# Performance work log

Measured on AMD Instinct MI355X. Metric: run time of the kernel, lower is better.

Reference implementation:

```python
import math
import jax, jax.numpy as jnp
from jax import lax
import numpy as np


D_MODEL = 1024
BATCH = 2
SEQ = 8192
DEPTH = 2

N_META = 16
CHUNK = 128
PAD = CHUNK
ROPE_THETA = 10000.0
EPS = 1e-6
LB_FLOOR = 1e-30
RET_HEADS = 4
RET_DK = 128
RET_DV = 256
HG_HEADS = 8
HG_DK = 128
HG_DV = 128
DA_HEADS = 8
DA_DH = 64
DA_DV = 2 * DA_DH
N_BRANCH = 3
BRANCH_WIDTH = 1024
D_FF = 2816
CONV_W = 3
Q_BLOCK = 128
MASK_VALUE = -1e30
RET_QK_W = RET_HEADS * RET_DK
RET_V_W = RET_HEADS * RET_DV
HG_K_W = HG_HEADS * HG_DK
HG_V_W = HG_HEADS * HG_DV
DA_QK_W = DA_HEADS * 2 * DA_DH
DA_V_W = DA_HEADS * DA_DV
IN_SPLITS = (RET_QK_W, RET_QK_W, RET_V_W, RET_V_W, HG_K_W, HG_K_W, HG_V_W, HG_V_W, DA_QK_W, DA_QK_W, DA_V_W, N_BRANCH * D_MODEL)
IN_WIDTH = sum(IN_SPLITS)
F32 = jnp.float32


def _rms(x):
    xf = x.astype(F32)
    return xf * lax.rsqrt(jnp.mean(xf * xf, axis=-1, keepdims=True) + EPS)


def rms_norm(x, g):
    return (_rms(x) * g.astype(F32)).astype(x.dtype)


def rope(x, pos):
    d = x.shape[-1]
    inv = ROPE_THETA ** (-jnp.arange(0, d, 2, dtype=F32) / d)
    ang = pos.astype(F32)[:, None] * inv[None, :]
    cos = jnp.cos(ang)[None, :, None, :]
    sin = jnp.sin(ang)[None, :, None, :]
    x1, x2 = jnp.split(x, 2, axis=-1)
    return jnp.concatenate([x1 * cos - x2 * sin, x2 * cos + x1 * sin], axis=-1)


def to_chunks(x):
    b, l = x.shape[:2]
    return jnp.swapaxes(x.reshape((b, l // CHUNK, CHUNK) + x.shape[2:]), 0, 1)


def from_chunks(x):
    n, b = x.shape[:2]
    return jnp.swapaxes(x, 0, 1).reshape((b, n * CHUNK) + x.shape[3:])


def retention(q, k, v, gate, valid, pos):
    b = q.shape[0]
    q = rope(q, pos)
    k = jnp.where(valid[None, :, None, None], rope(k, pos) * RET_DK ** -0.5, 0.0)
    log_g = jnp.log1p(-jnp.exp2(-5.0 - jnp.arange(RET_HEADS, dtype=F32)))
    idx = jnp.arange(CHUNK, dtype=F32)
    gap = idx[:, None] - idx[None, :]
    intra = jnp.where(gap >= 0, jnp.exp(log_g[:, None, None] * jnp.maximum(gap, 0.0)), 0.0)
    q_dec = jnp.exp(log_g[:, None] * (idx[None, :] + 1.0))
    k_dec = jnp.exp(log_g[:, None] * (CHUNK - 1.0 - idx[None, :]))
    c_dec = jnp.exp(log_g * CHUNK)[None, :, None, None]

    def step(state, xs):
        qc, kc, vc = xs
        s = jnp.einsum('bqhd,bkhd->bhqk', qc, kc) * intra[None]
        o = jnp.einsum('bhqk,bkhe->bqhe', s, vc) + jnp.einsum('bqhd,hq,bhde->bqhe', qc, q_dec, state)
        state = c_dec * state + jnp.einsum('bkhd,hk,bkhe->bhde', kc, k_dec, vc)
        return state, o

    s0 = jnp.zeros((b, RET_HEADS, RET_DK, RET_DV), F32)
    _, o = lax.scan(step, s0, (to_chunks(q), to_chunks(k), to_chunks(v)))
    o = _rms(from_chunks(o)) * jax.nn.silu(gate)
    return o.reshape(b, -1, RET_V_W)


def hgrn2(q, f_logit, inp, gate, lb, valid):
    b = q.shape[0]
    lbh = lb.reshape(HG_HEADS, HG_DK)
    log_f = jnp.logaddexp(jnp.log(jnp.maximum(lbh, LB_FLOOR)), jnp.log1p(-lbh) + jax.nn.log_sigmoid(f_logit))
    k = (1.0 - lbh) * jax.nn.sigmoid(-f_logit)
    v = jnp.where(valid[None, :, None, None], inp, 0.0)
    causal = jnp.tril(jnp.ones((CHUNK, CHUNK), bool))[None, :, :, None, None]

    def step(state, xs):
        qc, kc, vc, lfc = xs
        cb = jnp.cumsum(lfc, axis=1)
        rel = cb[:, :, None] - cb[:, None, :]
        dec = jnp.where(causal, jnp.exp(jnp.where(causal, rel, 0.0)), 0.0)
        a = jnp.einsum('bqhd,bkhd,bqkhd->bhqk', qc, kc, dec)
        o = jnp.einsum('bhqk,bkhe->bqhe', a, vc) + jnp.einsum('bqhd,bhde->bqhe', qc * jnp.exp(cb), state)
        c_end = cb[:, -1]
        state = jnp.exp(c_end)[..., None] * state + jnp.einsum('bkhd,bkhe->bhde', kc * jnp.exp(c_end[:, None] - cb), vc)
        return state, o

    s0 = jnp.zeros((b, HG_HEADS, HG_DK, HG_DV), F32)
    _, o = lax.scan(step, s0, (to_chunks(q), to_chunks(k), to_chunks(v), to_chunks(log_f)))
    o = _rms(from_chunks(o)) * jax.nn.silu(gate)
    return o.reshape(b, -1, HG_V_W)


def diff_attention(q, k, v, lam_p, subln_g, lambda_init, valid, pos):
    b, l = q.shape[:2]
    lp = lam_p.astype(F32)
    lam = jnp.exp(jnp.sum(lp[0] * lp[1])) - jnp.exp(jnp.sum(lp[2] * lp[3])) + lambda_init
    q = rope(q.reshape(b, l, 2 * DA_HEADS, DA_DH), pos).reshape(b, l, DA_HEADS, 2, DA_DH) * DA_DH ** -0.5
    k = rope(k.reshape(b, l, 2 * DA_HEADS, DA_DH), pos).reshape(b, l, DA_HEADS, 2, DA_DH)
    n_blk = l // Q_BLOCK
    q_blocks = jnp.swapaxes(q.reshape(b, n_blk, Q_BLOCK, DA_HEADS, 2, DA_DH), 0, 1)
    key_pos = jnp.arange(l)

    def block(args):
        qb, bi = args
        s = jnp.einsum('bqhmd,bkhmd->bhmqk', qb, k)
        q_pos = bi * Q_BLOCK + jnp.arange(Q_BLOCK)
        allowed = (key_pos[None, :] <= q_pos[:, None]) & valid[None, :]
        p = jax.nn.softmax(jnp.where(allowed, s, MASK_VALUE), axis=-1)
        w = p[:, :, 0] - lam * p[:, :, 1]
        return jnp.einsum('bhqk,bkhe->bqhe', w, v)

    o = lax.map(block, (q_blocks, jnp.arange(n_blk)))
    o = jnp.swapaxes(o, 0, 1).reshape(b, l, DA_HEADS, DA_DV)
    o = _rms(o) * subln_g.astype(F32) * (1.0 - lambda_init)
    return o.reshape(b, l, DA_V_W)


def mixer(hn, w_in, w_branch, w_out, lb, lam_p, subln_g, lambda_init, valid, pos):
    b, l, _ = hn.shape
    proj = (hn @ w_in).astype(F32)
    offs = [int(o) for o in np.cumsum(IN_SPLITS)[:-1]]
    rq, rk, rv, rg, hq, hf, hi, hg, dq, dk, dv, mg = jnp.split(proj, offs, axis=-1)
    o_ret = retention(rq.reshape(b, l, RET_HEADS, RET_DK), rk.reshape(b, l, RET_HEADS, RET_DK),
                      rv.reshape(b, l, RET_HEADS, RET_DV), rg.reshape(b, l, RET_HEADS, RET_DV), valid, pos)
    o_hg = hgrn2(hq.reshape(b, l, HG_HEADS, HG_DK), hf.reshape(b, l, HG_HEADS, HG_DK),
                 hi.reshape(b, l, HG_HEADS, HG_DV), hg.reshape(b, l, HG_HEADS, HG_DV), lb, valid)
    o_da = diff_attention(dq.reshape(b, l, DA_HEADS, 2, DA_DH), dk.reshape(b, l, DA_HEADS, 2, DA_DH),
                          dv.reshape(b, l, DA_HEADS, DA_DV), lam_p, subln_g, lambda_init, valid, pos)
    branches = jnp.stack([o_ret, o_hg, o_da], axis=2)
    y_b = jnp.einsum('blnc,ncd->blnd', branches, w_branch.astype(F32))
    gates = jax.nn.sigmoid(mg.reshape(b, l, N_BRANCH, D_MODEL))
    y = jnp.sum(gates * y_b, axis=2)
    return y.astype(hn.dtype) @ w_out


def conv_ffn(hn, w_ffn_in, conv_w, conv_b, w_ffn_out, valid):
    l = hn.shape[1]
    u = jnp.where(valid[None, :, None], hn @ w_ffn_in, 0.0)
    up = jnp.pad(u, ((0, 0), (CONV_W - 1, 0), (0, 0)))
    c = conv_b + sum(conv_w[j] * up[:, j:j + l] for j in range(CONV_W))
    gate, val = jnp.split(c, 2, axis=-1)
    return (jax.nn.silu(gate) * val) @ w_ffn_out


def setup_inputs(seed: int = 0) -> dict:
    key = jax.random.key(seed)
    ks = jax.random.split(key, 16)

    def nrm(k, shape, scale):
        return jax.random.normal(k, shape, F32) * scale

    return {
        'x': nrm(ks[0], (BATCH, SEQ, D_MODEL), 1.0),
        'meta': nrm(ks[1], (N_META, D_MODEL), 1.0),
        'norm_mix_g': 1.0 + nrm(ks[2], (DEPTH, D_MODEL), 0.02),
        'w_in': nrm(ks[3], (DEPTH, D_MODEL, IN_WIDTH), D_MODEL ** -0.5),
        'w_branch': nrm(ks[4], (DEPTH, N_BRANCH, BRANCH_WIDTH, D_MODEL), BRANCH_WIDTH ** -0.5),
        'w_out': nrm(ks[5], (DEPTH, D_MODEL, D_MODEL), D_MODEL ** -0.5),
        'hg_lb': nrm(ks[6], (DEPTH, HG_K_W), 0.1),
        'da_lambda': nrm(ks[7], (DEPTH, 4, DA_DH), 0.1),
        'da_subln_g': 1.0 + nrm(ks[8], (DEPTH, DA_DV), 0.02),
        'norm_ffn_g': 1.0 + nrm(ks[9], (DEPTH, D_MODEL), 0.02),
        'w_ffn_in': nrm(ks[10], (DEPTH, D_MODEL, 2 * D_FF), D_MODEL ** -0.5),
        'ffn_conv_w': nrm(ks[11], (DEPTH, CONV_W, 2 * D_FF), CONV_W ** -0.5),
        'ffn_conv_b': nrm(ks[12], (DEPTH, 2 * D_FF), 0.01),
        'w_ffn_out': nrm(ks[13], (DEPTH, D_FF, D_MODEL), D_FF ** -0.5),
        'norm_final_g': 1.0 + nrm(ks[14], (D_MODEL,), 0.02),
    }


def reference(x, meta, norm_mix_g, w_in, w_branch, w_out, hg_lb, da_lambda, da_subln_g,
              norm_ffn_g, w_ffn_in, ffn_conv_w, ffn_conv_b, w_ffn_out, norm_final_g):
    b, s, d = x.shape
    l = PAD + s
    h = jnp.concatenate([jnp.zeros((b, PAD - N_META, d), x.dtype),
                         jnp.broadcast_to(meta[None].astype(x.dtype), (b, N_META, d)), x], axis=1)
    t = jnp.arange(l)
    valid = t >= PAD - N_META
    pos = t - (PAD - N_META)
    lb_soft = jax.nn.softmax(hg_lb.astype(F32), axis=0)
    lbs = jnp.cumsum(lb_soft, axis=0) - lb_soft[0]
    for li in range(DEPTH):
        lambda_init = 0.8 - 0.6 * math.exp(-0.3 * li)
        h = h + mixer(rms_norm(h, norm_mix_g[li]), w_in[li], w_branch[li], w_out[li], lbs[li],
                      da_lambda[li], da_subln_g[li], lambda_init, valid, pos)
        h = h + conv_ffn(rms_norm(h, norm_ffn_g[li]), w_ffn_in[li], ffn_conv_w[li], ffn_conv_b[li],
                         w_ffn_out[li], valid)
    h = rms_norm(h, norm_final_g)
    return h[:, PAD:]
```

## Files before the change

kernel.hip:

```cpp
#include <hip/hip_runtime.h>
#include <hip/hip_cooperative_groups.h>
#include <cstdio>
#include <cstdint>
namespace cg = cooperative_groups;

typedef unsigned short bf16_t;
typedef __attribute__((ext_vector_type(8))) short bf16x8;
typedef __attribute__((ext_vector_type(4))) short bf16x4;
typedef __attribute__((ext_vector_type(4))) float f32x4;
typedef __attribute__((ext_vector_type(4))) unsigned u32x4;

#define DEV __device__ __forceinline__
#define MFMA(a, b, c) __builtin_amdgcn_mfma_f32_16x16x32_bf16(a, b, c, 0, 0, 0)

constexpr int LT = 8320;
constexpr int NCH = 65;
constexpr int NTHR = 512;
constexpr int LDS_BYTES = 144 * 1024;
constexpr int INW = 13312;
constexpr int DFF = 2816;

constexpr size_t SZ_ACT = (size_t)LT * 1024 * 2;
constexpr size_t OFF_WIN = 0;
constexpr size_t OFF_WB = OFF_WIN + (size_t)INW * 1024 * 2;
constexpr size_t OFF_WO = OFF_WB + (size_t)3 * 1024 * 1024 * 2;
constexpr size_t OFF_WFI = OFF_WO + (size_t)1024 * 1024 * 2;
constexpr size_t OFF_WFO = OFF_WFI + (size_t)5632 * 1024 * 2;
constexpr size_t OFF_H = OFF_WFO + (size_t)1024 * 2816 * 2;
constexpr size_t OFF_HN = OFF_H + (size_t)2 * 128 * 1024 * 4;
constexpr size_t OFF_R128 = OFF_HN + SZ_ACT;
constexpr size_t OFF_R64 = OFF_R128 + (size_t)LT * 64 * 8;
constexpr size_t OFF_CTR = OFF_R64 + (size_t)LT * 32 * 8;
constexpr size_t OFF_XBAR = OFF_CTR + 256;
constexpr size_t XBAR_BYTES = 3456 * 4;
constexpr size_t OFF_ARENA = OFF_XBAR + XBAR_BYTES;
constexpr size_t OFF_RQ = OFF_ARENA;
constexpr size_t OFF_RK = OFF_RQ + SZ_ACT / 2;
constexpr size_t OFF_RKT = OFF_RK + SZ_ACT / 2;
constexpr size_t OFF_RVT = OFF_RKT + SZ_ACT / 2;
constexpr size_t OFF_HQ = OFF_RVT + SZ_ACT;
constexpr size_t OFF_HK = OFF_HQ + SZ_ACT;
constexpr size_t OFF_HCB = OFF_HK + SZ_ACT;
constexpr size_t OFF_HKET = OFF_HCB + 2 * SZ_ACT;
constexpr size_t OFF_HVT = OFF_HKET + SZ_ACT;
constexpr size_t OFF_DQ = OFF_HVT + SZ_ACT;
constexpr size_t OFF_DK = OFF_DQ + SZ_ACT;
constexpr size_t OFF_DVT = OFF_DK + SZ_ACT;
constexpr size_t OFF_ORET = OFF_DVT + SZ_ACT;
constexpr size_t OFF_OHG = OFF_ORET + SZ_ACT;
constexpr size_t OFF_STR = OFF_OHG + SZ_ACT;
constexpr size_t OFF_STH = OFF_STR + SZ_ACT;
constexpr size_t OFF_HDEC = OFF_STH + SZ_ACT;
constexpr size_t OFF_END = OFF_HDEC + (size_t)65 * 1024 * 4;
constexpr size_t OFF_G = OFF_RQ;
constexpr size_t OFF_Y = OFF_HK;
constexpr size_t OFF_ODA = OFF_HKET;
constexpr size_t OFF_U = OFF_ARENA;
constexpr size_t OFF_GF = OFF_U + (size_t)LT * 5632 * 2;

struct Params {
  const float* in[15];
  float* out;
  unsigned char* ws;
};

DEV int get_tid() { int t = threadIdx.x; asm volatile("" : "+v"(t)); return t; }
DEV int get_bid() { int b = blockIdx.x; asm volatile("" : "+s"(b)); return b; }
DEV float* hrow(const Params& p, int b, int t) {
  return (t < 128) ? (float*)(p.ws + OFF_H) + (size_t)(b * 128 + t) * 1024 : p.out + ((size_t)b * 8192 + (t - 128)) * 1024;
}
typedef __bf16 hwbf16x2 __attribute__((ext_vector_type(2)));
typedef float hwf32x2 __attribute__((ext_vector_type(2)));
DEV unsigned pack2(float a, float b) {
  hwf32x2 f = {a, b};
  hwbf16x2 h = __builtin_convertvector(f, hwbf16x2);
  return __builtin_bit_cast(unsigned, h);
}
DEV bf16_t f2bf(float f) { return (bf16_t)(pack2(f, f) & 0xffffu); }
DEV float bf2f(bf16_t h) { return __uint_as_float(((unsigned)h) << 16); }
DEV uint2 pack4(f32x4 v) { uint2 r; r.x = pack2(v[0], v[1]); r.y = pack2(v[2], v[3]); return r; }
DEV float silu_f(float x) { return x / (1.f + __expf(-x)); }
DEV float sigmoid_f(float x) { return 1.f / (1.f + __expf(-x)); }
DEV float ex2(float x) { return __builtin_amdgcn_exp2f(x); }
DEV bf16x8 ldfrag(const bf16_t* base, int stride, int row, int k) {
  return *(const bf16x8*)(base + row * stride + k);
}

template <int BN, bool TRANS>
DEV void gemm_compute(f32x4 (&acc)[2][BN / 32], const bf16_t* as, const bf16_t* bs) {
  constexpr int NJ = BN / 32, LS = 72;
#pragma unroll
  for (int ks = 0; ks < 2; ks++) {
    bf16x8 a0 = *(const bf16x8*)(as + ks * 32);
    bf16x8 a1 = *(const bf16x8*)(as + 16 * LS + ks * 32);
#pragma unroll
    for (int j = 0; j < NJ; j++) {
      bf16x8 bb = *(const bf16x8*)(bs + j * 16 * LS + ks * 32);
      if (TRANS) {
        acc[0][j] = MFMA(a0, bb, acc[0][j]);
        acc[1][j] = MFMA(a1, bb, acc[1][j]);
      } else {
        acc[0][j] = MFMA(bb, a0, acc[0][j]);
        acc[1][j] = MFMA(bb, a1, acc[1][j]);
      }
    }
  }
}

template <int BN, bool TRANS>
DEV void gemm_acc(f32x4 (&acc)[2][BN / 32], const bf16_t* __restrict__ A, int lda,
                  const bf16_t* __restrict__ Bt, int ldb, int K, bf16_t* lds) {
  constexpr int LS = 72, A_SZ = 128 * LS, B_SZ = BN * LS, NB = BN / 64;
  const int tid = get_tid(), lane = tid & 63, wave = tid >> 6, wm = wave >> 1, wn = wave & 1;
  const int lr = lane & 15, lg = lane >> 4;
  bf16_t* As = lds;
  bf16_t* Bs = lds + 2 * A_SZ;
  const int crow = tid >> 3, ckc = (tid & 7) * 8;
  const bf16_t* ga = A + (size_t)crow * lda + ckc;
  const bf16_t* gb = Bt + (size_t)crow * ldb + ckc;
  u32x4 ra0, ra1, rb0, rb1, rb2, rb3;
#define GLOAD(k0)                                                        \
  ra0 = *(const u32x4*)(ga + (k0));                                      \
  ra1 = *(const u32x4*)(ga + (size_t)64 * lda + (k0));                   \
  rb0 = *(const u32x4*)(gb + (k0));                                      \
  rb1 = *(const u32x4*)(gb + (size_t)64 * ldb + (k0));                   \
  if (NB == 4) {                                                         \
    rb2 = *(const u32x4*)(gb + (size_t)128 * ldb + (k0));                \
    rb3 = *(const u32x4*)(gb + (size_t)192 * ldb + (k0));                \
  }
#define LSTORE(buf)                                                      \
  *(u32x4*)(As + (buf) * A_SZ + crow * LS + ckc) = ra0;                  \
  *(u32x4*)(As + (buf) * A_SZ + (crow + 64) * LS + ckc) = ra1;           \
  *(u32x4*)(Bs + (buf) * B_SZ + crow * LS + ckc) = rb0;                  \
  *(u32x4*)(Bs + (buf) * B_SZ + (crow + 64) * LS + ckc) = rb1;           \
  if (NB == 4) {                                                         \
    *(u32x4*)(Bs + (buf) * B_SZ + (crow + 128) * LS + ckc) = rb2;        \
    *(u32x4*)(Bs + (buf) * B_SZ + (crow + 192) * LS + ckc) = rb3;        \
  }
  const int nk = K / 64;
  const int aoff = (wm * 32 + lr) * LS + lg * 8;
  const int boff = (wn * (BN / 2) + lr) * LS + lg * 8;
  GLOAD(0)
  __syncthreads();
  LSTORE(0)
  GLOAD(64)
  __syncthreads();
  for (int kt = 0; kt < nk; kt++) {
    const int cur = kt & 1;
    LSTORE(cur ^ 1)
    {
      const int kn = (kt + 2 < nk) ? kt + 2 : nk - 1;
      GLOAD(kn * 64)
    }
    gemm_compute<BN, TRANS>(acc, As + cur * A_SZ + aoff, Bs + cur * B_SZ + boff);
    __syncthreads();
  }
#undef GLOAD
#undef LSTORE
}

DEV void gemm256_compute(f32x4 (&acc)[4][8], const bf16_t* as, const bf16_t* bs) {
  constexpr int LS = 72;
#pragma unroll
  for (int ks = 0; ks < 2; ks++) {
    bf16x8 a[4];
#pragma unroll
    for (int i = 0; i < 4; i++) a[i] = *(const bf16x8*)(as + i * 16 * LS + ks * 32);
#pragma unroll
    for (int j = 0; j < 8; j++) {
      bf16x8 bb = *(const bf16x8*)(bs + j * 16 * LS + ks * 32);
#pragma unroll
      for (int i = 0; i < 4; i++) acc[i][j] = MFMA(bb, a[i], acc[i][j]);
    }
  }
}

DEV void gemm256_acc(f32x4 (&acc)[4][8], const bf16_t* __restrict__ A, int lda, int m_valid,
                     const bf16_t* __restrict__ Bt, int ldb, int K, bf16_t* lds) {
  constexpr int LS = 72, T_SZ = 256 * LS;
  const int tid = get_tid(), lane = tid & 63, wave = tid >> 6, wm = wave >> 1, wn = wave & 1;
  const int lr = lane & 15, lg = lane >> 4;
  bf16_t* As = lds;
  bf16_t* Bs = lds + 2 * T_SZ;
  const int crow = tid >> 3, ckc = (tid & 7) * 8;
  const bf16_t* ga0 = A + (size_t)min(crow, m_valid - 1) * lda + ckc;
  const bf16_t* ga1 = A + (size_t)min(crow + 64, m_valid - 1) * lda + ckc;
  const bf16_t* ga2 = A + (size_t)min(crow + 128, m_valid - 1) * lda + ckc;
  const bf16_t* ga3 = A + (size_t)min(crow + 192, m_valid - 1) * lda + ckc;
  const bf16_t* gb = Bt + (size_t)crow * ldb + ckc;
  u32x4 ra0, ra1, ra2, ra3, rb0, rb1, rb2, rb3;
#define GLOAD(k0)                                                        \
  ra0 = *(const u32x4*)(ga0 + (k0));                                     \
  ra1 = *(const u32x4*)(ga1 + (k0));                                     \
  ra2 = *(const u32x4*)(ga2 + (k0));                                     \
  ra3 = *(const u32x4*)(ga3 + (k0));                                     \
  rb0 = *(const u32x4*)(gb + (k0));                                      \
  rb1 = *(const u32x4*)(gb + (size_t)64 * ldb + (k0));                   \
  rb2 = *(const u32x4*)(gb + (size_t)128 * ldb + (k0));                  \
  rb3 = *(const u32x4*)(gb + (size_t)192 * ldb + (k0));
#define LSTORE(buf)                                                      \
  *(u32x4*)(As + (buf) * T_SZ + crow * LS + ckc) = ra0;                  \
  *(u32x4*)(As + (buf) * T_SZ + (crow + 64) * LS + ckc) = ra1;           \
  *(u32x4*)(As + (buf) * T_SZ + (crow + 128) * LS + ckc) = ra2;          \
  *(u32x4*)(As + (buf) * T_SZ + (crow + 192) * LS + ckc) = ra3;          \
  *(u32x4*)(Bs + (buf) * T_SZ + crow * LS + ckc) = rb0;                  \
  *(u32x4*)(Bs + (buf) * T_SZ + (crow + 64) * LS + ckc) = rb1;           \
  *(u32x4*)(Bs + (buf) * T_SZ + (crow + 128) * LS + ckc) = rb2;          \
  *(u32x4*)(Bs + (buf) * T_SZ + (crow + 192) * LS + ckc) = rb3;
  const int nk = K / 64;
  const int aoff = (wm * 64 + lr) * LS + lg * 8;
  const int boff = (wn * 128 + lr) * LS + lg * 8;
  GLOAD(0)
  __syncthreads();
  LSTORE(0)
  GLOAD(64)
  __syncthreads();
  for (int kt = 0; kt < nk; kt++) {
    const int cur = kt & 1;
    LSTORE(cur ^ 1)
    {
      const int kn = (kt + 2 < nk) ? kt + 2 : nk - 1;
      GLOAD(kn * 64)
    }
    gemm256_compute(acc, As + cur * T_SZ + aoff, Bs + cur * T_SZ + boff);
    __syncthreads();
  }
#undef GLOAD
#undef LSTORE
}

DEV void tconv_tile(const float* __restrict__ src, int K, int N, bf16_t* __restrict__ dst, int tk, int tn, float* tile) {
  const int tid = get_tid();
  const int r = tid >> 4, c4 = (tid & 15) * 4;
#pragma unroll
  for (int i = 0; i < 2; i++) {
    const int rr = r + i * 32;
    float4 v = *(const float4*)(src + (size_t)(tk * 64 + rr) * N + tn * 64 + c4);
    tile[rr * 65 + c4 + 0] = v.x; tile[rr * 65 + c4 + 1] = v.y; tile[rr * 65 + c4 + 2] = v.z; tile[rr * 65 + c4 + 3] = v.w;
  }
  __syncthreads();
  const int n = tid >> 3, k8 = (tid & 7) * 8;
  uint4 o;
  o.x = pack2(tile[(k8 + 0) * 65 + n], tile[(k8 + 1) * 65 + n]);
  o.y = pack2(tile[(k8 + 2) * 65 + n], tile[(k8 + 3) * 65 + n]);
  o.z = pack2(tile[(k8 + 4) * 65 + n], tile[(k8 + 5) * 65 + n]);
  o.w = pack2(tile[(k8 + 6) * 65 + n], tile[(k8 + 7) * 65 + n]);
  *(uint4*)(dst + (size_t)(tn * 64 + n) * K + tk * 64 + k8) = o;
  __syncthreads();
}

DEV void phase_convert(const Params& p, int layer, unsigned char* lds) {
  unsigned char* ws = p.ws;
  float* tile = (float*)lds;
  for (int item = get_bid(); item < 6464; item += gridDim.x) {
    const float* src; bf16_t* dst; int K, N, idx;
    if (item < 3328) { idx = item; src = p.in[3] + (size_t)layer * 1024 * INW; K = 1024; N = INW; dst = (bf16_t*)(ws + OFF_WIN); }
    else if (item < 3328 + 768) { idx = item - 3328; int br = idx >> 8; idx &= 255; src = p.in[4] + ((size_t)layer * 3 + br) * 1024 * 1024; K = 1024; N = 1024; dst = (bf16_t*)(ws + OFF_WB) + (size_t)br * 1024 * 1024; }
    else if (item < 3328 + 1024) { idx = item - 4096; src = p.in[5] + (size_t)layer * 1024 * 1024; K = 1024; N = 1024; dst = (bf16_t*)(ws + OFF_WO); }
    else if (item < 4352 + 1408) { idx = item - 4352; src = p.in[10] + (size_t)layer * 1024 * 5632; K = 1024; N = 5632; dst = (bf16_t*)(ws + OFF_WFI); }
    else { idx = item - 5760; src = p.in[13] + (size_t)layer * 2816 * 1024; K = 2816; N = 1024; dst = (bf16_t*)(ws + OFF_WFO); }
    const int ntn = N / 64;
    tconv_tile(src, K, N, dst, idx / ntn, idx % ntn, tile);
  }
}

DEV void phase_init(const Params& p) {
  unsigned char* ws = p.ws;
  const int gt = get_bid() * NTHR + get_tid(), gs = gridDim.x * NTHR;
  for (int idx = gt; idx < 2 * LT * 256; idx += gs) {
    const int row = idx >> 8, c4 = (idx & 255) * 4;
    const int b = row / LT, t = row - b * LT;
    float4 v;
    if (t < 112) v = make_float4(0.f, 0.f, 0.f, 0.f);
    else if (t < 128) v = *(const float4*)(p.in[1] + (size_t)(t - 112) * 1024 + c4);
    else v = *(const float4*)(p.in[0] + ((size_t)b * 8192 + (t - 128)) * 1024 + c4);
    *(float4*)(hrow(p, b, t) + c4) = v;
  }
  float2* R128 = (float2*)(ws + OFF_R128);
  float2* R64 = (float2*)(ws + OFF_R64);
  for (int idx = gt; idx < LT * 96; idx += gs) {
    const int t = idx / 96, f = idx - t * 96;
    float inv;
    if (f < 64) inv = powf(10000.f, -(float)(2 * f) / 128.f);
    else inv = powf(10000.f, -(float)(2 * (f - 64)) / 64.f);
    const float ang = (float)(t - 112) * inv;
    const double ad = (double)ang;
    const double n = rint(ad * 0.15915494309189535);
    const float rr = (float)(ad - n * 6.283185307179586);
    float2 cs; cs.x = __cosf(rr); cs.y = __sinf(rr);
    if (f < 64) R128[(size_t)t * 64 + f] = cs; else R64[(size_t)t * 32 + (f - 64)] = cs;
  }
}

DEV void phase_norm(const Params& p, int b, const float* __restrict__ g, bf16_t* __restrict__ dst) {
  const int lane = get_tid() & 63, wave = get_tid() >> 6;
  for (int row = get_bid() * 8 + wave; row < LT; row += gridDim.x * 8) {
    const float* src = hrow(p, b, row);
    float4 v[4]; float ss = 0.f;
#pragma unroll
    for (int k = 0; k < 4; k++) { v[k] = *(const float4*)(src + k * 256 + lane * 4); ss += v[k].x * v[k].x + v[k].y * v[k].y + v[k].z * v[k].z + v[k].w * v[k].w; }
#pragma unroll
    for (int o = 1; o < 64; o <<= 1) ss += __shfl_xor(ss, o);
    const float rs = rsqrtf(ss * (1.f / 1024.f) + 1e-6f);
#pragma unroll
    for (int k = 0; k < 4; k++) {
      float4 gg = *(const float4*)(g + k * 256 + lane * 4);
      uint2 o; o.x = pack2(v[k].x * rs * gg.x, v[k].y * rs * gg.y); o.y = pack2(v[k].z * rs * gg.z, v[k].w * rs * gg.w);
      *(uint2*)(dst + (size_t)row * 1024 + k * 256 + lane * 4) = o;
    }
  }
}

DEV void phase_final(const Params& p) {
  const float* g = p.in[14];
  const int lane = get_tid() & 63, wave = get_tid() >> 6;
  for (int row = get_bid() * 8 + wave; row < 2 * 8192; row += gridDim.x * 8) {
    const float* src = p.out + (size_t)row * 1024;
    float4 v[4]; float ss = 0.f;
#pragma unroll
    for (int k = 0; k < 4; k++) { v[k] = *(const float4*)(src + k * 256 + lane * 4); ss += v[k].x * v[k].x + v[k].y * v[k].y + v[k].z * v[k].z + v[k].w * v[k].w; }
#pragma unroll
    for (int o = 1; o < 64; o <<= 1) ss += __shfl_xor(ss, o);
    const float rs = rsqrtf(ss * (1.f / 1024.f) + 1e-6f);
#pragma unroll
    for (int k = 0; k < 4; k++) {
      float4 gg = *(const float4*)(g + k * 256 + lane * 4);
      float4 o = make_float4(v[k].x * rs * gg.x, v[k].y * rs * gg.y, v[k].z * rs * gg.z, v[k].w * rs * gg.w);
      *(float4*)(p.out + (size_t)row * 1024 + k * 256 + lane * 4) = o;
    }
  }
}

DEV void tile_map(int it, int MT, int NG, int& mt, int& nt) {
  const int ng = it / (MT * NG), rem = it - ng * (MT * NG);
  mt = rem / NG; nt = ng * NG + (rem - mt * NG);
}
DEV int vblock() { const int b = get_bid(), G = (int)gridDim.x; return ((G & 7) == 0) ? (b & 7) * (G >> 3) + (b >> 3) : b; }

DEV void phase_projA(const Params& p, int layer, unsigned char* ldsraw) {
  unsigned char* ws = p.ws;
  bf16_t* lds = (bf16_t*)ldsraw;
  const bf16_t* HN = (const bf16_t*)(ws + OFF_HN);
  const bf16_t* WIN = (const bf16_t*)(ws + OFF_WIN);
  const float2* R128 = (const float2*)(ws + OFF_R128);
  const float2* R64 = (const float2*)(ws + OFF_R64);
  for (int item = vblock(); item < 65 * 32; item += gridDim.x) {
    int nt, mt; tile_map(item, 65, 4, mt, nt);
    int n0, seg, segstart;
    if (nt < 8) { n0 = nt * 256; seg = nt < 2 ? 0 : (nt < 4 ? 1 : 2); segstart = seg == 0 ? 0 : (seg == 1 ? 512 : 1024); }
    else if (nt < 20) { n0 = 3072 + (nt - 8) * 256; seg = 3 + (nt - 8) / 4; segstart = 3072 + (seg - 3) * 1024; }
    else { n0 = 7168 + (nt - 20) * 256; seg = 6 + (nt - 20) / 4; segstart = 7168 + (seg - 6) * 1024; }
    const bf16_t* A = HN + (size_t)mt * 128 * 1024;
    const bf16_t* Bt = WIN + (size_t)n0 * 1024;
    f32x4 acc[2][8];
#pragma unroll
    for (int i = 0; i < 2; i++)
#pragma unroll
      for (int j = 0; j < 8; j++) acc[i][j] = (f32x4){0.f, 0.f, 0.f, 0.f};
    if (seg == 0 || seg == 3 || seg == 6 || seg == 7) {
      gemm_acc<256, false>(acc, A, 1024, Bt, 1024, 1024, lds);
      const int tid = get_tid(), lane = tid & 63, wave = tid >> 6, wm = wave >> 1, wn = wave & 1; const int lr = lane & 15, lg = lane >> 4; (void)tid; (void)lane; (void)wm; (void)wn; (void)lr; (void)lg;
      const int cw = (n0 - segstart) + wn * 128;
      bf16_t* dstb; int ld;
      if (seg == 0) { dstb = (bf16_t*)(ws + OFF_RQ); ld = 512; }
      else if (seg == 3) { dstb = (bf16_t*)(ws + OFF_HQ); ld = 1024; }
      else if (seg == 6) { dstb = (bf16_t*)(ws + OFF_DQ); ld = 1024; }
      else { dstb = (bf16_t*)(ws + OFF_DK); ld = 1024; }
#pragma unroll
      for (int i = 0; i < 2; i++) {
        const int t = mt * 128 + wm * 32 + i * 16 + lr;
        if (seg == 0) {
          const float2* tab = R128 + (size_t)t * 64;
#pragma unroll
          for (int j = 0; j < 4; j++)
#pragma unroll
            for (int r = 0; r < 4; r++) {
              float2 cs = tab[j * 16 + lg * 4 + r];
              float x1 = acc[i][j][r], x2 = acc[i][j + 4][r];
              acc[i][j][r] = x1 * cs.x - x2 * cs.y;
              acc[i][j + 4][r] = x2 * cs.x + x1 * cs.y;
            }
        } else if (seg == 6 || seg == 7) {
          const float2* tab = R64 + (size_t)t * 32;
          const float sc = (seg == 6) ? (0.125f * 1.4426950408889634f) : 1.f;
#pragma unroll
          for (int jq = 0; jq < 4; jq++) {
            const int j = (jq & 1) + (jq >> 1) * 4;
#pragma unroll
            for (int r = 0; r < 4; r++) {
              float2 cs = tab[(jq & 1) * 16 + lg * 4 + r];
              float x1 = acc[i][j][r], x2 = acc[i][j + 2][r];
              acc[i][j][r] = (x1 * cs.x - x2 * cs.y) * sc;
              acc[i][j + 2][r] = (x2 * cs.x + x1 * cs.y) * sc;
            }
          }
        }
        bf16_t* dst = dstb + (size_t)t * ld + cw;
#pragma unroll
        for (int j = 0; j < 8; j++) *(uint2*)(dst + j * 16 + lg * 4) = pack4(acc[i][j]);
      }
    } else {
      gemm_acc<256, true>(acc, A, 1024, Bt, 1024, 1024, lds);
      const int tid = get_tid(), lane = tid & 63, wave = tid >> 6, wm = wave >> 1, wn = wave & 1; const int lr = lane & 15, lg = lane >> 4; (void)tid; (void)lane; (void)wm; (void)wn; (void)lr; (void)lg;
      const int cw = (n0 - segstart) + wn * 128;
      if (seg == 1) {
        bf16_t* RK = (bf16_t*)(ws + OFF_RK);
        bf16_t* RKT = (bf16_t*)(ws + OFF_RKT);
        const int h = cw >> 7;
        const float l2g = log2f(1.f - ex2(-5.f - (float)h));
#pragma unroll
        for (int i = 0; i < 2; i++) {
          const int mb = wm * 32 + i * 16 + lg * 4;
#pragma unroll
          for (int j = 0; j < 4; j++)
#pragma unroll
            for (int r = 0; r < 4; r++) {
              const int t = mt * 128 + mb + r;
              float2 cs = R128[(size_t)t * 64 + j * 16 + lr];
              const float sc = (t >= 112) ? 0.08838834764831845f : 0.f;
              float x1 = acc[i][j][r], x2 = acc[i][j + 4][r];
              acc[i][j][r] = (x1 * cs.x - x2 * cs.y) * sc;
              acc[i][j + 4][r] = (x2 * cs.x + x1 * cs.y) * sc;
            }
#pragma unroll
          for (int j = 0; j < 8; j++) {
            const int col = cw + j * 16 + lr;
            f32x4 kd;
#pragma unroll
            for (int r = 0; r < 4; r++) {
              const int t = mt * 128 + mb + r;
              RK[(size_t)t * 512 + col] = f2bf(acc[i][j][r]);
              kd[r] = acc[i][j][r] * ex2(l2g * (float)(127 - (mb + r)));
            }
            *(uint2*)(RKT + (size_t)col * LT + mt * 128 + mb) = pack4(kd);
          }
        }
      } else if (seg == 2 || seg == 5 || seg == 8) {
        bf16_t* dT = (bf16_t*)(ws + (seg == 2 ? OFF_RVT : (seg == 5 ? OFF_HVT : OFF_DVT)));
#pragma unroll
        for (int i = 0; i < 2; i++) {
          const int mb = wm * 32 + i * 16 + lg * 4;
#pragma unroll
          for (int j = 0; j < 8; j++) {
            const int col = cw + j * 16 + lr;
            f32x4 v = acc[i][j];
            if (seg == 5) {
#pragma unroll
              for (int r = 0; r < 4; r++) if (mt * 128 + mb + r < 112) v[r] = 0.f;
            }
            *(uint2*)(dT + (size_t)col * LT + mt * 128 + mb) = pack4(v);
          }
        }
      } else {
        float* Lf = (float*)ldsraw;
        float* HCB = (float*)(ws + OFF_HCB);
        bf16_t* HK = (bf16_t*)(ws + OFF_HK);
        bf16_t* HKET = (bf16_t*)(ws + OFF_HKET);
        float* HDEC = (float*)(ws + OFF_HDEC);
        const float* lbp = p.in[6];
#pragma unroll
        for (int j = 0; j < 8; j++) {
          const int col = cw + j * 16 + lr;
          float lb = 0.f;
          if (layer == 1) lb = 1.f / (1.f + __expf(lbp[col] - lbp[1024 + col]));
#pragma unroll
          for (int i = 0; i < 2; i++)
#pragma unroll
            for (int r = 0; r < 4; r++) {
              const int m = wm * 32 + i * 16 + lg * 4 + r;
              const float z = acc[i][j][r];
              const float kk = (1.f - lb) / (1.f + __expf(z));
              const float lf = fmaxf(log1pf(-kk), -69.0776f);
              acc[i][j][r] = kk;
              Lf[m * 260 + wn * 128 + j * 16 + lr] = lf;
            }
        }
        __syncthreads();
        {
          const int colL = tid & 255, half = tid >> 8;
          float run = 0.f;
          for (int rr = 0; rr < 64; rr++) {
            float* q = &Lf[(half * 64 + rr) * 260 + colL];
            run += *q; *q = run;
          }
        }
        __syncthreads();
#pragma unroll
        for (int j = 0; j < 8; j++) {
          const int colL = wn * 128 + j * 16 + lr;
          const int col = cw + j * 16 + lr;
          const float ft = Lf[63 * 260 + colL];
          const float cend = Lf[127 * 260 + colL] + ft;
#pragma unroll
          for (int i = 0; i < 2; i++) {
            const int mb = wm * 32 + i * 16 + lg * 4;
            f32x4 ke;
#pragma unroll
            for (int r = 0; r < 4; r++) {
              const int m = mb + r;
              const int t = mt * 128 + m;
              const float cb = Lf[m * 260 + colL] + (m >= 64 ? ft : 0.f);
              HCB[(size_t)t * 1024 + col] = cb;
              HK[(size_t)t * 1024 + col] = f2bf(acc[i][j][r]);
              ke[r] = acc[i][j][r] * __expf(cend - cb);
              if (m == 127) HDEC[mt * 1024 + col] = __expf(cend);
            }
            *(uint2*)(HKET + (size_t)col * LT + mt * 128 + mb) = pack4(ke);
          }
        }
        __syncthreads();
      }
    }
  }
}

DEV void phase_U(const Params& p, unsigned char* ldsraw) {
  unsigned char* ws = p.ws;
  bf16_t* lds = (bf16_t*)ldsraw;
  for (int item = get_bid(); item < 1040; item += gridDim.x) {
    const bf16_t *A, *Bt; bf16_t* dst;
    if (item < 520) {
      const int h = item & 3, rest = item >> 2, mh = rest & 1, c = rest >> 1;
      A = (const bf16_t*)(ws + OFF_RVT) + (size_t)(h * 256 + mh * 128) * LT + c * 128;
      Bt = (const bf16_t*)(ws + OFF_RKT) + (size_t)(h * 128) * LT + c * 128;
      dst = (bf16_t*)(ws + OFF_STR) + ((size_t)(h * 65 + c) * 256 + mh * 128) * 128;
    } else {
      const int it = item - 520, h = it & 7, c = it >> 3;
      A = (const bf16_t*)(ws + OFF_HVT) + (size_t)(h * 128) * LT + c * 128;
      Bt = (const bf16_t*)(ws + OFF_HKET) + (size_t)(h * 128) * LT + c * 128;
      dst = (bf16_t*)(ws + OFF_STH) + ((size_t)(h * 65 + c) * 128) * 128;
    }
    f32x4 acc[2][4];
#pragma unroll
    for (int i = 0; i < 2; i++)
#pragma unroll
      for (int j = 0; j < 4; j++) acc[i][j] = (f32x4){0.f, 0.f, 0.f, 0.f};
    gemm_acc<128, false>(acc, A, LT, Bt, LT, 128, lds);
      const int tid = get_tid(), lane = tid & 63, wave = tid >> 6, wm = wave >> 1, wn = wave & 1; const int lr = lane & 15, lg = lane >> 4; (void)tid; (void)lane; (void)wm; (void)wn; (void)lr; (void)lg;
#pragma unroll
    for (int i = 0; i < 2; i++)
#pragma unroll
      for (int j = 0; j < 4; j++)
        *(uint2*)(dst + (size_t)(wm * 32 + i * 16 + lr) * 128 + wn * 64 + j * 16 + lg * 4) = pack4(acc[i][j]);
  }
}

DEV void phase_scan(const Params& p) {
  unsigned char* ws = p.ws;
  const float* HDEC = (const float*)(ws + OFF_HDEC);
  for (int task = get_bid() * NTHR + get_tid(); task < 65536; task += gridDim.x * NTHR) {
    bf16_t* base; size_t stride; int h, d4; bool hg;
    float dec0 = 0.f;
    if (task < 32768) {
      const int v = task; d4 = (v & 31) * 4; const int e = (v >> 5) & 255; h = v >> 13; hg = false;
      base = (bf16_t*)(ws + OFF_STR) + ((size_t)(h * 65) * 256 + e) * 128 + d4; stride = 256 * 128;
      dec0 = ex2(128.f * log2f(1.f - ex2(-5.f - (float)h)));
    } else {
      const int v = task - 32768; d4 = (v & 31) * 4; const int e = (v >> 5) & 127; h = v >> 12; hg = true;
      base = (bf16_t*)(ws + OFF_STH) + ((size_t)(h * 65) * 128 + e) * 128 + d4; stride = 128 * 128;
    }
    float c0 = 0.f, c1 = 0.f, c2 = 0.f, c3 = 0.f;
    for (int cg0 = 0; cg0 < 65; cg0 += 13) {
      uint2 u[13]; float4 dc[13];
#pragma unroll
      for (int k = 0; k < 13; k++) {
        u[k] = *(const uint2*)(base + (size_t)(cg0 + k) * stride);
        if (hg) dc[k] = *(const float4*)(HDEC + (size_t)(cg0 + k) * 1024 + h * 128 + d4);
        else dc[k] = make_float4(dec0, dec0, dec0, dec0);
      }
#pragma unroll
      for (int k = 0; k < 13; k++) {
        uint2 o; o.x = pack2(c0, c1); o.y = pack2(c2, c3);
        *(uint2*)(base + (size_t)(cg0 + k) * stride) = o;
        c0 = dc[k].x * c0 + bf2f((bf16_t)(u[k].x & 0xffff));
        c1 = dc[k].y * c1 + bf2f((bf16_t)(u[k].x >> 16));
        c2 = dc[k].z * c2 + bf2f((bf16_t)(u[k].y & 0xffff));
        c3 = dc[k].w * c3 + bf2f((bf16_t)(u[k].y >> 16));
      }
    }
  }
}

DEV void attn_item(const Params& p, int layer, int h, int qb, float lam, bf16_t* lds) {
  unsigned char* ws = p.ws;
  const bf16_t* DQ = (const bf16_t*)(ws + OFF_DQ);
  bf16_t* ODA = (bf16_t*)(ws + OFF_ODA);
  const bf16_t* DK = (const bf16_t*)(ws + OFF_DK);
  const bf16_t* DVT = (const bf16_t*)(ws + OFF_DVT);
  constexpr int PS = 136, XS = 132;
  constexpr int TS = 128 * PS;
  bf16_t* KV = lds;
  float* X = (float*)lds;
  const int tid = get_tid(), lane = tid & 63, wave = tid >> 6;
  const int lr = lane & 15, lg = lane >> 4;
  const int grp = wave >> 2, wq = wave & 3;
  const int t0 = qb * 128;
  const int lrow = tid >> 4, lc8 = (tid & 15) * 8;
  const bf16_t* gq = DQ + (size_t)(t0 + wq * 32 + lr) * 1024 + h * 128 + grp * 64 + lg * 8;
  const bf16x8 a00 = *(const bf16x8*)(gq);
  const bf16x8 a01 = *(const bf16x8*)(gq + 32);
  const bf16x8 a10 = *(const bf16x8*)(gq + (size_t)16 * 1024);
  const bf16x8 a11 = *(const bf16x8*)(gq + (size_t)16 * 1024 + 32);
  f32x4 o[2][8];
#pragma unroll
  for (int i = 0; i < 2; i++)
#pragma unroll
    for (int j = 0; j < 8; j++) o[i][j] = (f32x4){0.f, 0.f, 0.f, 0.f};
  float mrun0 = -1e30f, mrun1 = -1e30f, lrun0 = 0.f, lrun1 = 0.f;
  u32x4 rk0, rk1, rk2, rk3, rv0, rv1, rv2, rv3;
  const unsigned ko = (unsigned)(lrow * 1024 + h * 128 + lc8);
  const unsigned vo = (unsigned)((h * 128 + lrow) * LT + lc8);
#define ALOAD(kbn)                                                              \
  rk0 = *(const u32x4*)(DK + (ko + (unsigned)(kbn) * 131072u));                 \
  rk1 = *(const u32x4*)(DK + (ko + (unsigned)(kbn) * 131072u + 32768u));        \
  rk2 = *(const u32x4*)(DK + (ko + (unsigned)(kbn) * 131072u + 65536u));        \
  rk3 = *(const u32x4*)(DK + (ko + (unsigned)(kbn) * 131072u + 98304u));        \
  rv0 = *(const u32x4*)(DVT + (vo + (unsigned)(kbn) * 128u));                   \
  rv1 = *(const u32x4*)(DVT + (vo + (unsigned)(kbn) * 128u + 32u * LT));        \
  rv2 = *(const u32x4*)(DVT + (vo + (unsigned)(kbn) * 128u + 64u * LT));        \
  rv3 = *(const u32x4*)(DVT + (vo + (unsigned)(kbn) * 128u + 96u * LT));
#define ASTORE(sp)                                                              \
  *(u32x4*)((sp)) = rk0;                                                        \
  *(u32x4*)((sp) + 32 * PS) = rk1;                                              \
  *(u32x4*)((sp) + 64 * PS) = rk2;                                              \
  *(u32x4*)((sp) + 96 * PS) = rk3;                                              \
  *(u32x4*)((sp) + 2 * TS) = rv0;                                               \
  *(u32x4*)((sp) + 2 * TS + 32 * PS) = rv1;                                     \
  *(u32x4*)((sp) + 2 * TS + 64 * PS) = rv2;                                     \
  *(u32x4*)((sp) + 2 * TS + 96 * PS) = rv3;
  ALOAD(0)
  const int qrow0 = t0 + wq * 32 + lr;
  __syncthreads();
  ASTORE(KV + lrow * PS + lc8)
  {
    const int kb1 = qb > 0 ? 1 : 0;
    ALOAD(kb1)
  }
  __syncthreads();
  for (int kb = 0; kb <= qb; kb++) {
    const int cur = kb & 1;
    const bf16_t* kp = KV + cur * TS + lr * PS + grp * 64 + lg * 8;
    const bf16_t* vq = KV + 2 * TS + cur * TS + lr * PS + lg * 4;
    {
      bf16_t* sp = KV + (cur ^ 1) * TS + lrow * PS + lc8;
      ASTORE(sp)
    }
    __builtin_amdgcn_sched_barrier(0);
    f32x4 s[2][8];
    {
#pragma unroll
      for (int j = 0; j < 8; j++) {
        const bf16x8 kf0 = *(const bf16x8*)(kp + j * 16 * PS);
        const bf16x8 kf1 = *(const bf16x8*)(kp + j * 16 * PS + 32);
        s[0][j] = MFMA(kf0, a00, ((f32x4){0.f, 0.f, 0.f, 0.f}));
        s[1][j] = MFMA(kf0, a10, ((f32x4){0.f, 0.f, 0.f, 0.f}));
        s[0][j] = MFMA(kf1, a01, s[0][j]);
        s[1][j] = MFMA(kf1, a11, s[1][j]);
      }
    }
    __builtin_amdgcn_sched_barrier(0);
    {
      const int kbn = (kb + 2 <= qb) ? kb + 2 : qb;
      ALOAD(kbn)
    }
    __builtin_amdgcn_sched_barrier(0);
    if (kb == qb || kb == 0) {
#pragma unroll
      for (int i = 0; i < 2; i++)
#pragma unroll
        for (int j = 0; j < 8; j++)
#pragma unroll
          for (int r = 0; r < 4; r++) {
            const int key = kb * 128 + j * 16 + lg * 4 + r;
            if (key > qrow0 + 16 * i || key < 112) s[i][j][r] = -1e30f;
          }
    }
    float al[2];
#pragma unroll
    for (int i = 0; i < 2; i++) {
      float mx = -1e30f;
#pragma unroll
      for (int j = 0; j < 8; j++)
#pragma unroll
        for (int r = 0; r < 4; r++) mx = fmaxf(mx, s[i][j][r]);
      mx = fmaxf(mx, __shfl_xor(mx, 16));
      mx = fmaxf(mx, __shfl_xor(mx, 32));
      const float mold = i == 0 ? mrun0 : mrun1;
      const float mnew = fmaxf(mold, mx);
      al[i] = ex2(mold - mnew);
      float ps = 0.f;
#pragma unroll
      for (int j = 0; j < 8; j++)
#pragma unroll
        for (int r = 0; r < 4; r++) { const float pv = ex2(s[i][j][r] - mnew); s[i][j][r] = pv; ps += pv; }
      if (i == 0) { mrun0 = mnew; lrun0 = lrun0 * al[0] + ps; } else { mrun1 = mnew; lrun1 = lrun1 * al[1] + ps; }
    }
    if (__builtin_amdgcn_ballot_w64(al[0] != 1.f || al[1] != 1.f) != 0ull) {
#pragma unroll
      for (int i = 0; i < 2; i++) {
        float ao[4];
#pragma unroll
        for (int r = 0; r < 4; r++) ao[r] = __shfl(al[i], lg * 4 + r);
#pragma unroll
        for (int je = 0; je < 8; je++)
#pragma unroll
          for (int r = 0; r < 4; r++) o[i][je][r] *= ao[r];
      }
    }
#pragma unroll
    for (int ks = 0; ks < 4; ks++) {
      union { u32x4 u; bf16x8 v; } pf0, pf1;
      pf0.u[0] = pack2(s[0][2 * ks][0], s[0][2 * ks][1]);
      pf0.u[1] = pack2(s[0][2 * ks][2], s[0][2 * ks][3]);
      pf0.u[2] = pack2(s[0][2 * ks + 1][0], s[0][2 * ks + 1][1]);
      pf0.u[3] = pack2(s[0][2 * ks + 1][2], s[0][2 * ks + 1][3]);
      pf1.u[0] = pack2(s[1][2 * ks][0], s[1][2 * ks][1]);
      pf1.u[1] = pack2(s[1][2 * ks][2], s[1][2 * ks][3]);
      pf1.u[2] = pack2(s[1][2 * ks + 1][0], s[1][2 * ks + 1][1]);
      pf1.u[3] = pack2(s[1][2 * ks + 1][2], s[1][2 * ks + 1][3]);
#pragma unroll
      for (int je = 0; je < 8; je++) {
        const bf16_t* vp = vq + je * 16 * PS + ks * 32;
        union { uint2 u[2]; bf16x8 v; } vf;
        vf.u[0] = *(const uint2*)vp;
        vf.u[1] = *(const uint2*)(vp + 16);
        o[0][je] = MFMA(pf0.v, vf.v, o[0][je]);
        o[1][je] = MFMA(pf1.v, vf.v, o[1][je]);
      }
    }
    __builtin_amdgcn_sched_barrier(0);
    __syncthreads();
  }
#undef ASTORE
#undef ALOAD
#pragma unroll
  for (int i = 0; i < 2; i++) {
    float l = i == 0 ? lrun0 : lrun1;
    l += __shfl_xor(l, 16);
    l += __shfl_xor(l, 32);
    const float inv = l > 0.f ? 1.f / l : 0.f;
#pragma unroll
    for (int r = 0; r < 4; r++) {
      const float ir = __shfl(inv, lg * 4 + r);
#pragma unroll
      for (int je = 0; je < 8; je++) o[i][je][r] *= ir;
    }
  }
  __syncthreads();
  if (grp == 1) {
#pragma unroll
    for (int i = 0; i < 2; i++)
#pragma unroll
      for (int je = 0; je < 8; je++)
#pragma unroll
        for (int r = 0; r < 4; r++) X[(wq * 32 + i * 16 + lg * 4 + r) * XS + je * 16 + lr] = o[i][je][r];
  }
  __syncthreads();
  if (grp == 0) {
    int ly = layer; asm volatile("" : "+s"(ly));
    const float li = (ly == 0) ? 0.2f : 0.35550906759f;
    const float* sg = p.in[8] + ly * 128;
#pragma unroll
    for (int i = 0; i < 2; i++) {
      float ss[4] = {0.f, 0.f, 0.f, 0.f};
#pragma unroll
      for (int je = 0; je < 8; je++)
#pragma unroll
        for (int r = 0; r < 4; r++) {
          const float v = o[i][je][r] - lam * X[(wq * 32 + i * 16 + lg * 4 + r) * XS + je * 16 + lr];
          o[i][je][r] = v; ss[r] += v * v;
        }
#pragma unroll
      for (int r = 0; r < 4; r++) {
        float s2 = ss[r];
        s2 += __shfl_xor(s2, 1); s2 += __shfl_xor(s2, 2); s2 += __shfl_xor(s2, 4); s2 += __shfl_xor(s2, 8);
        ss[r] = rsqrtf(s2 * (1.f / 128.f) + 1e-6f) * (1.f - li);
      }
#pragma unroll
      for (int je = 0; je < 8; je++) {
        const float g = sg[je * 16 + lr];
#pragma unroll
        for (int r = 0; r < 4; r++)
          ODA[(size_t)(t0 + wq * 32 + i * 16 + lg * 4 + r) * 1024 + h * 128 + je * 16 + lr] = f2bf(o[i][je][r] * ss[r] * g);
      }
    }
  }
}

DEV void ret_item(const Params& p, int h, int c, bf16_t* lds) {
  unsigned char* ws = p.ws;
  const bf16_t* RQ = (const bf16_t*)(ws + OFF_RQ);
  const bf16_t* RK = (const bf16_t*)(ws + OFF_RK);
  const bf16_t* RVT = (const bf16_t*)(ws + OFF_RVT);
  const bf16_t* STR = (const bf16_t*)(ws + OFF_STR);
  bf16_t* ORET = (bf16_t*)(ws + OFF_ORET);
  constexpr int PS = 136;
  bf16_t* Qs = lds;
  bf16_t* Ks = lds + 128 * PS;
  bf16_t* Big = lds + 2 * 128 * PS;
  float* RED = (float*)(lds + 2 * 128 * PS + 256 * PS);
  const int tid = get_tid(), lane = tid & 63, wave = tid >> 6, wm = wave >> 1, wn = wave & 1;
  const int lr = lane & 15, lg = lane >> 4;
  const int t0 = c * 128;
  const int lrow = tid >> 4, lc8 = (tid & 15) * 8;
  const float l2g = log2f(1.f - ex2(-5.f - (float)h));
#pragma unroll
  for (int i = 0; i < 4; i++) {
    const int row = lrow + i * 32;
    *(uint4*)(Qs + row * PS + lc8) = *(const uint4*)(RQ + (size_t)(t0 + row) * 512 + h * 128 + lc8);
    *(uint4*)(Ks + row * PS + lc8) = *(const uint4*)(RK + (size_t)(t0 + row) * 512 + h * 128 + lc8);
  }
#pragma unroll
  for (int i = 0; i < 8; i++) {
    const int row = lrow + i * 32;
    *(uint4*)(Big + row * PS + lc8) = *(const uint4*)(STR + ((size_t)(h * 65 + c) * 256 + row) * 128 + lc8);
  }
  __syncthreads();
  f32x4 s[2][4];
  f32x4 o[2][8];
#pragma unroll
  for (int i = 0; i < 2; i++) {
#pragma unroll
    for (int j = 0; j < 4; j++) s[i][j] = (f32x4){0.f, 0.f, 0.f, 0.f};
#pragma unroll
    for (int j = 0; j < 8; j++) o[i][j] = (f32x4){0.f, 0.f, 0.f, 0.f};
  }
#pragma unroll
  for (int ks = 0; ks < 4; ks++) {
    bf16x8 a0 = ldfrag(Qs, PS, wm * 32 + lr, ks * 32 + lg * 8);
    bf16x8 a1 = ldfrag(Qs, PS, wm * 32 + 16 + lr, ks * 32 + lg * 8);
#pragma unroll
    for (int j = 0; j < 4; j++) {
      bf16x8 bb = ldfrag(Ks, PS, wn * 64 + j * 16 + lr, ks * 32 + lg * 8);
      s[0][j] = MFMA(bb, a0, s[0][j]);
      s[1][j] = MFMA(bb, a1, s[1][j]);
    }
#pragma unroll
    for (int j = 0; j < 8; j++) {
      bf16x8 bb = ldfrag(Big, PS, wn * 128 + j * 16 + lr, ks * 32 + lg * 8);
      o[0][j] = MFMA(bb, a0, o[0][j]);
      o[1][j] = MFMA(bb, a1, o[1][j]);
    }
    __builtin_amdgcn_sched_barrier(0);
  }
#pragma unroll
  for (int i = 0; i < 2; i++) {
    const int q = wm * 32 + i * 16 + lr;
    const float qd = ex2(l2g * (float)(q + 1));
#pragma unroll
    for (int j = 0; j < 8; j++)
#pragma unroll
      for (int r = 0; r < 4; r++) o[i][j][r] *= qd;
  }
  __syncthreads();
#pragma unroll
  for (int i = 0; i < 2; i++) {
    const int q = wm * 32 + i * 16 + lr;
#pragma unroll
    for (int j = 0; j < 4; j++) {
      f32x4 v;
#pragma unroll
      for (int r = 0; r < 4; r++) {
        const int key = wn * 64 + j * 16 + lg * 4 + r;
        v[r] = (key <= q) ? s[i][j][r] * ex2(l2g * (float)(q - key)) : 0.f;
      }
      *(uint2*)(Ks + q * PS + wn * 64 + j * 16 + lg * 4) = pack4(v);
    }
  }
#pragma unroll
  for (int i = 0; i < 8; i++) {
    const int row = lrow + i * 32;
    *(uint4*)(Big + row * PS + lc8) = *(const uint4*)(RVT + (size_t)(h * 256 + row) * LT + t0 + lc8);
  }
  __syncthreads();
#pragma unroll
  for (int ks = 0; ks < 4; ks++) {
    bf16x8 a0 = ldfrag(Ks, PS, wm * 32 + lr, ks * 32 + lg * 8);
    bf16x8 a1 = ldfrag(Ks, PS, wm * 32 + 16 + lr, ks * 32 + lg * 8);
#pragma unroll
    for (int j = 0; j < 8; j++) {
      bf16x8 bb = ldfrag(Big, PS, wn * 128 + j * 16 + lr, ks * 32 + lg * 8);
      o[0][j] = MFMA(bb, a0, o[0][j]);
      o[1][j] = MFMA(bb, a1, o[1][j]);
    }
    __builtin_amdgcn_sched_barrier(0);
  }
#pragma unroll
  for (int i = 0; i < 2; i++) {
    float ss = 0.f;
#pragma unroll
    for (int j = 0; j < 8; j++)
#pragma unroll
      for (int r = 0; r < 4; r++) ss += o[i][j][r] * o[i][j][r];
    ss += __shfl_xor(ss, 16);
    ss += __shfl_xor(ss, 32);
    if (lg == 0) RED[(wm * 32 + i * 16 + lr) * 2 + wn] = ss;
  }
  __syncthreads();
#pragma unroll
  for (int i = 0; i < 2; i++) {
    const int q = wm * 32 + i * 16 + lr;
    const float rs = rsqrtf((RED[q * 2] + RED[q * 2 + 1]) * (1.f / 256.f) + 1e-6f);
#pragma unroll
    for (int j = 0; j < 8; j++) {
      f32x4 v = o[i][j];
#pragma unroll
      for (int r = 0; r < 4; r++) v[r] *= rs;
      *(uint2*)(ORET + (size_t)(t0 + q) * 1024 + h * 256 + wn * 128 + j * 16 + lg * 4) = pack4(v);
    }
  }
}

DEV void hg_item(const Params& p, int h, int c, bf16_t* lds) {
  unsigned char* ws = p.ws;
  const bf16_t* HQ = (const bf16_t*)(ws + OFF_HQ);
  const bf16_t* HK = (const bf16_t*)(ws + OFF_HK);
  const float* HCB = (const float*)(ws + OFF_HCB);
  const bf16_t* HVT = (const bf16_t*)(ws + OFF_HVT);
  const bf16_t* STH = (const bf16_t*)(ws + OFF_STH);
  bf16_t* OHG = (bf16_t*)(ws + OFF_OHG);
  constexpr int PS = 136;
  bf16_t* Qp = lds;
  bf16_t* Kp = lds + 128 * PS;
  bf16_t* As = lds + 2 * 128 * PS;
  float* RED = (float*)(lds + 2 * 128 * PS + 256 * PS);
  const int tid = get_tid(), lane = tid & 63, wave = tid >> 6, wm = wave >> 1, wn = wave & 1;
  const int lr = lane & 15, lg = lane >> 4;
  const int t0 = c * 128, colb = h * 128;
  const int lrow = tid >> 4, lc8 = (tid & 15) * 8;
#pragma unroll
  for (int i = 0; i < 4; i++) {
    const int row = lrow + i * 32;
    const size_t g = (size_t)(t0 + row) * 1024 + colb + lc8;
    uint4 qv = *(const uint4*)(HQ + g);
    float4 c0 = *(const float4*)(HCB + g), c1 = *(const float4*)(HCB + g + 4);
    float4 r0 = make_float4(0.f, 0.f, 0.f, 0.f), r1 = r0;
    if (row >= 32) {
      const size_t gr = (size_t)(t0 + (row & ~31) - 1) * 1024 + colb + lc8;
      r0 = *(const float4*)(HCB + gr); r1 = *(const float4*)(HCB + gr + 4);
    }
    uint4 ov;
    ov.x = pack2(bf2f((bf16_t)(qv.x & 0xffff)) * __expf(c0.x - r0.x), bf2f((bf16_t)(qv.x >> 16)) * __expf(c0.y - r0.y));
    ov.y = pack2(bf2f((bf16_t)(qv.y & 0xffff)) * __expf(c0.z - r0.z), bf2f((bf16_t)(qv.y >> 16)) * __expf(c0.w - r0.w));
    ov.z = pack2(bf2f((bf16_t)(qv.z & 0xffff)) * __expf(c1.x - r1.x), bf2f((bf16_t)(qv.z >> 16)) * __expf(c1.y - r1.y));
    ov.w = pack2(bf2f((bf16_t)(qv.w & 0xffff)) * __expf(c1.z - r1.z), bf2f((bf16_t)(qv.w >> 16)) * __expf(c1.w - r1.w));
    *(uint4*)(Qp + row * PS + lc8) = ov;
  }
  for (int I = 0; I < 4; I++) {
    const int nrows = 32 * (I + 1);
    float4 r0 = make_float4(0.f, 0.f, 0.f, 0.f), r1 = r0;
    if (I > 0) {
      const size_t gr = (size_t)(t0 + 32 * I - 1) * 1024 + colb + lc8;
      r0 = *(const float4*)(HCB + gr); r1 = *(const float4*)(HCB + gr + 4);
    }
#pragma unroll
    for (int i = 0; i < 4; i++) {
      const int row = lrow + i * 32;
      if (row < nrows) {
        const size_t g = (size_t)(t0 + row) * 1024 + colb + lc8;
        uint4 kv = *(const uint4*)(HK + g);
        float4 c0 = *(const float4*)(HCB + g), c1 = *(const float4*)(HCB + g + 4);
        uint4 ov;
        ov.x = pack2(bf2f((bf16_t)(kv.x & 0xffff)) * __expf(fminf(r0.x - c0.x, 80.f)), bf2f((bf16_t)(kv.x >> 16)) * __expf(fminf(r0.y - c0.y, 80.f)));
        ov.y = pack2(bf2f((bf16_t)(kv.y & 0xffff)) * __expf(fminf(r0.z - c0.z, 80.f)), bf2f((bf16_t)(kv.y >> 16)) * __expf(fminf(r0.w - c0.w, 80.f)));
        ov.z = pack2(bf2f((bf16_t)(kv.z & 0xffff)) * __expf(fminf(r1.x - c1.x, 80.f)), bf2f((bf16_t)(kv.z >> 16)) * __expf(fminf(r1.y - c1.y, 80.f)));
        ov.w = pack2(bf2f((bf16_t)(kv.w & 0xffff)) * __expf(fminf(r1.z - c1.z, 80.f)), bf2f((bf16_t)(kv.w >> 16)) * __expf(fminf(r1.w - c1.w, 80.f)));
        *(uint4*)(Kp + row * PS + lc8) = ov;
      }
    }
    __syncthreads();
    if (wave * 16 < nrows) {
      f32x4 a2[2];
      a2[0] = (f32x4){0.f, 0.f, 0.f, 0.f}; a2[1] = a2[0];
#pragma unroll
      for (int ks = 0; ks < 4; ks++) {
        bf16x8 bb = ldfrag(Kp, PS, wave * 16 + lr, ks * 32 + lg * 8);
        bf16x8 a0 = ldfrag(Qp, PS, 32 * I + lr, ks * 32 + lg * 8);
        bf16x8 a1 = ldfrag(Qp, PS, 32 * I + 16 + lr, ks * 32 + lg * 8);
        a2[0] = MFMA(bb, a0, a2[0]);
        a2[1] = MFMA(bb, a1, a2[1]);
      }
#pragma unroll
      for (int i = 0; i < 2; i++) {
        const int q = 32 * I + i * 16 + lr;
        f32x4 v;
#pragma unroll
        for (int r = 0; r < 4; r++) { const int key = wave * 16 + lg * 4 + r; v[r] = (key <= q) ? a2[i][r] : 0.f; }
        *(uint2*)(As + q * PS + wave * 16 + lg * 4) = pack4(v);
      }
    } else {
#pragma unroll
      for (int i = 0; i < 2; i++) {
        const int q = 32 * I + i * 16 + lr;
        *(uint2*)(As + q * PS + wave * 16 + lg * 4) = make_uint2(0u, 0u);
      }
    }
    __syncthreads();
  }
#pragma unroll
  for (int i = 0; i < 4; i++) {
    const int row = lrow + i * 32;
    *(uint4*)(Kp + row * PS + lc8) = *(const uint4*)(HVT + (size_t)(colb + row) * LT + t0 + lc8);
  }
  __syncthreads();
  f32x4 o[2][4];
#pragma unroll
  for (int i = 0; i < 2; i++)
#pragma unroll
    for (int j = 0; j < 4; j++) o[i][j] = (f32x4){0.f, 0.f, 0.f, 0.f};
#pragma unroll
  for (int ks = 0; ks < 4; ks++) {
    bf16x8 a0 = ldfrag(As, PS, wm * 32 + lr, ks * 32 + lg * 8);
    bf16x8 a1 = ldfrag(As, PS, wm * 32 + 16 + lr, ks * 32 + lg * 8);
#pragma unroll
    for (int j = 0; j < 4; j++) {
      bf16x8 bb = ldfrag(Kp, PS, wn * 64 + j * 16 + lr, ks * 32 + lg * 8);
      o[0][j] = MFMA(bb, a0, o[0][j]);
      o[1][j] = MFMA(bb, a1, o[1][j]);
    }
    __builtin_amdgcn_sched_barrier(0);
  }
  __syncthreads();
#pragma unroll
  for (int i = 0; i < 4; i++) {
    const int row = lrow + i * 32;
    const size_t g = (size_t)(t0 + row) * 1024 + colb + lc8;
    uint4 qv = *(const uint4*)(HQ + g);
    float4 c0 = *(const float4*)(HCB + g), c1 = *(const float4*)(HCB + g + 4);
    uint4 ov;
    ov.x = pack2(bf2f((bf16_t)(qv.x & 0xffff)) * __expf(c0.x), bf2f((bf16_t)(qv.x >> 16)) * __expf(c0.y));
    ov.y = pack2(bf2f((bf16_t)(qv.y & 0xffff)) * __expf(c0.z), bf2f((bf16_t)(qv.y >> 16)) * __expf(c0.w));
    ov.z = pack2(bf2f((bf16_t)(qv.z & 0xffff)) * __expf(c1.x), bf2f((bf16_t)(qv.z >> 16)) * __expf(c1.y));
    ov.w = pack2(bf2f((bf16_t)(qv.w & 0xffff)) * __expf(c1.z), bf2f((bf16_t)(qv.w >> 16)) * __expf(c1.w));
    *(uint4*)(Qp + row * PS + lc8) = ov;
    *(uint4*)(Kp + row * PS + lc8) = *(const uint4*)(STH + ((size_t)(h * 65 + c) * 128 + row) * 128 + lc8);
  }
  __syncthreads();
#pragma unroll
  for (int ks = 0; ks < 4; ks++) {
    bf16x8 a0 = ldfrag(Qp, PS, wm * 32 + lr, ks * 32 + lg * 8);
    bf16x8 a1 = ldfrag(Qp, PS, wm * 32 + 16 + lr, ks * 32 + lg * 8);
#pragma unroll
    for (int j = 0; j < 4; j++) {
      bf16x8 bb = ldfrag(Kp, PS, wn * 64 + j * 16 + lr, ks * 32 + lg * 8);
      o[0][j] = MFMA(bb, a0, o[0][j]);
      o[1][j] = MFMA(bb, a1, o[1][j]);
    }
    __builtin_amdgcn_sched_barrier(0);
  }
#pragma unroll
  for (int i = 0; i < 2; i++) {
    float ss = 0.f;
#pragma unroll
    for (int j = 0; j < 4; j++)
#pragma unroll
      for (int r = 0; r < 4; r++) ss += o[i][j][r] * o[i][j][r];
    ss += __shfl_xor(ss, 16);
    ss += __shfl_xor(ss, 32);
    if (lg == 0) RED[(wm * 32 + i * 16 + lr) * 2 + wn] = ss;
  }
  __syncthreads();
#pragma unroll
  for (int i = 0; i < 2; i++) {
    const int q = wm * 32 + i * 16 + lr;
    const float rs = rsqrtf((RED[q * 2] + RED[q * 2 + 1]) * (1.f / 128.f) + 1e-6f);
#pragma unroll
    for (int j = 0; j < 4; j++) {
      f32x4 v = o[i][j];
#pragma unroll
      for (int r = 0; r < 4; r++) v[r] *= rs;
      *(uint2*)(OHG + (size_t)(t0 + q) * 1024 + colb + wn * 64 + j * 16 + lg * 4) = pack4(v);
    }
  }
}

DEV void phase_O(const Params& p, int layer, int qidx, unsigned char* ldsraw) {
  bf16_t* lds = (bf16_t*)ldsraw;
  int* ctr = (int*)(p.ws + OFF_CTR) + qidx;
  int* sitem = (int*)(ldsraw + LDS_BYTES - 16);
  const float* lp = p.in[7] + layer * 256;
  float d0 = 0.f, d1 = 0.f;
  for (int i = 0; i < 64; i++) { d0 += lp[i] * lp[64 + i]; d1 += lp[128 + i] * lp[192 + i]; }
  int ly = layer; asm volatile("" : "+s"(ly));
  const float li = (ly == 0) ? 0.2f : 0.35550906759f;
  const float lam = __uint_as_float(__builtin_amdgcn_readfirstlane(__float_as_uint(__expf(d0) - __expf(d1) + li)));
  const int tid0 = get_tid();
  for (;;) {
    __syncthreads();
    if (tid0 == 0) *sitem = atomicAdd(ctr, 1);
    __syncthreads();
    const int item = __builtin_amdgcn_readfirstlane(*sitem);
    if (item >= 1300) break;
    if (item < 520) attn_item(p, layer, item & 7, 64 - (item >> 3), lam, lds);
    else if (item < 780) ret_item(p, (item - 520) & 3, (item - 520) >> 2, lds);
    else hg_item(p, (item - 780) & 7, (item - 780) >> 3, lds);
  }
}

DEV void phase_G(const Params& p, unsigned char* ldsraw) {
  unsigned char* ws = p.ws;
  bf16_t* lds = (bf16_t*)ldsraw;
  const bf16_t* HN = (const bf16_t*)(ws + OFF_HN);
  const bf16_t* WIN = (const bf16_t*)(ws + OFF_WIN);
  for (int item = vblock(); item < 33 * 20; item += gridDim.x) {
    int nt, mt; tile_map(item, 33, 4, mt, nt);
    int n0, cb; bf16_t* dst; int ld; bool gate;
    if (nt < 4) { n0 = 2048 + nt * 256; cb = nt * 256; dst = (bf16_t*)(ws + OFF_ORET); ld = 1024; gate = true; }
    else if (nt < 8) { n0 = 6144 + (nt - 4) * 256; cb = (nt - 4) * 256; dst = (bf16_t*)(ws + OFF_OHG); ld = 1024; gate = true; }
    else { n0 = 10240 + (nt - 8) * 256; cb = (nt - 8) * 256; dst = (bf16_t*)(ws + OFF_G); ld = 3072; gate = false; }
    f32x4 acc[4][8];
#pragma unroll
    for (int i = 0; i < 4; i++)
#pragma unroll
      for (int j = 0; j < 8; j++) acc[i][j] = (f32x4){0.f, 0.f, 0.f, 0.f};
    gemm256_acc(acc, HN + (size_t)mt * 256 * 1024, 1024, LT - mt * 256, WIN + (size_t)n0 * 1024, 1024, 1024, lds);
    const int tid = get_tid(), lane = tid & 63, wave = tid >> 6, wm = wave >> 1, wn = wave & 1; const int lr = lane & 15, lg = lane >> 4;
#pragma unroll
    for (int i = 0; i < 4; i++) {
      const int t = mt * 256 + wm * 64 + i * 16 + lr;
      if (t < LT) {
#pragma unroll
        for (int j = 0; j < 8; j++) {
          bf16_t* d = dst + (size_t)t * ld + cb + wn * 128 + j * 16 + lg * 4;
          f32x4 v;
          if (gate) {
            uint2 ov = *(const uint2*)d;
            v[0] = bf2f((bf16_t)(ov.x & 0xffff)) * silu_f(acc[i][j][0]);
            v[1] = bf2f((bf16_t)(ov.x >> 16)) * silu_f(acc[i][j][1]);
            v[2] = bf2f((bf16_t)(ov.y & 0xffff)) * silu_f(acc[i][j][2]);
            v[3] = bf2f((bf16_t)(ov.y >> 16)) * silu_f(acc[i][j][3]);
          } else {
#pragma unroll
            for (int r = 0; r < 4; r++) v[r] = sigmoid_f(acc[i][j][r]);
          }
          *(uint2*)d = pack4(v);
        }
      }
    }
  }
}

DEV f32x4 mini_gemm16(const bf16_t* __restrict__ A16, int lda, const bf16_t* __restrict__ Bt16, int ldb, int k0, int klen, int lane) {
  const int lr = lane & 15, lg = lane >> 4;
  const bf16_t* pa = A16 + (size_t)lr * lda + k0 + lg * 8;
  const bf16_t* pb = Bt16 + (size_t)lr * ldb + k0 + lg * 8;
  f32x4 acc = (f32x4){0.f, 0.f, 0.f, 0.f};
#pragma unroll 4
  for (int k = 0; k < klen; k += 32) {
    bf16x8 a = *(const bf16x8*)(pa + k);
    bf16x8 b = *(const bf16x8*)(pb + k);
    acc = MFMA(b, a, acc);
  }
  return acc;
}

DEV void phase_Y(const Params& p, unsigned char* ldsraw) {
  unsigned char* ws = p.ws;
  bf16_t* lds = (bf16_t*)ldsraw;
  const bf16_t* WB = (const bf16_t*)(ws + OFF_WB);
  const bf16_t* G = (const bf16_t*)(ws + OFF_G);
  bf16_t* Y = (bf16_t*)(ws + OFF_Y);
  for (int item = vblock(); item < 64 * 8 + 64; item += gridDim.x) {
    if (item >= 512) {
      const int lane = get_tid() & 63, wave = get_tid() >> 6, lr = lane & 15, lg = lane >> 4;
      const int n0 = (item - 512) * 16;
      f32x4* red = (f32x4*)ldsraw;
      __syncthreads();
#pragma unroll 1
      for (int br = 0; br < 3; br++) {
        const bf16_t* Ab = (const bf16_t*)(ws + (br == 0 ? OFF_ORET : (br == 1 ? OFF_OHG : OFF_ODA))) + (size_t)112 * 1024;
        red[(br * 8 + wave) * 64 + lane] = mini_gemm16(Ab, 1024, WB + ((size_t)br * 1024 + n0) * 1024, 1024, wave * 128, 128, lane);
      }
      __syncthreads();
      if (wave == 0) {
        f32x4 y = (f32x4){0.f, 0.f, 0.f, 0.f};
#pragma unroll
        for (int br = 0; br < 3; br++) {
          f32x4 a = red[(br * 8) * 64 + lane];
#pragma unroll
          for (int w = 1; w < 8; w++) a += red[(br * 8 + w) * 64 + lane];
          uint2 gv = *(const uint2*)(G + (size_t)(112 + lr) * 3072 + br * 1024 + n0 + lg * 4);
          y[0] += bf2f((bf16_t)(gv.x & 0xffff)) * a[0];
          y[1] += bf2f((bf16_t)(gv.x >> 16)) * a[1];
          y[2] += bf2f((bf16_t)(gv.y & 0xffff)) * a[2];
          y[3] += bf2f((bf16_t)(gv.y >> 16)) * a[3];
        }
        *(uint2*)(Y + (size_t)(112 + lr) * 1024 + n0 + lg * 4) = pack4(y);
      }
      continue;
    }
    int nt, mt; tile_map(item, 64, 4, mt, nt); mt += 1;
    f32x4 y[2][4];
#pragma unroll
    for (int i = 0; i < 2; i++)
#pragma unroll
      for (int j = 0; j < 4; j++) y[i][j] = (f32x4){0.f, 0.f, 0.f, 0.f};
#pragma unroll 1
    for (int br = 0; br < 3; br++) {
      const bf16_t* Ab = (const bf16_t*)(ws + (br == 0 ? OFF_ORET : (br == 1 ? OFF_OHG : OFF_ODA))) + (size_t)mt * 128 * 1024;
      f32x4 acc[2][4];
#pragma unroll
      for (int i = 0; i < 2; i++)
#pragma unroll
        for (int j = 0; j < 4; j++) acc[i][j] = (f32x4){0.f, 0.f, 0.f, 0.f};
      gemm_acc<128, false>(acc, Ab, 1024, WB + ((size_t)br * 1024 + nt * 128) * 1024, 1024, 1024, lds);
      const int tid = get_tid(), lane = tid & 63, wave = tid >> 6, wm = wave >> 1, wn = wave & 1; const int lr = lane & 15, lg = lane >> 4;
#pragma unroll
      for (int i = 0; i < 2; i++) {
        const int t = mt * 128 + wm * 32 + i * 16 + lr;
#pragma unroll
        for (int j = 0; j < 4; j++) {
          uint2 gv = *(const uint2*)(G + (size_t)t * 3072 + br * 1024 + nt * 128 + wn * 64 + j * 16 + lg * 4);
          y[i][j][0] += bf2f((bf16_t)(gv.x & 0xffff)) * acc[i][j][0];
          y[i][j][1] += bf2f((bf16_t)(gv.x >> 16)) * acc[i][j][1];
          y[i][j][2] += bf2f((bf16_t)(gv.y & 0xffff)) * acc[i][j][2];
          y[i][j][3] += bf2f((bf16_t)(gv.y >> 16)) * acc[i][j][3];
        }
      }
    }
    const int tid = get_tid(), lane = tid & 63, wave = tid >> 6, wm = wave >> 1, wn = wave & 1; const int lr = lane & 15, lg = lane >> 4;
#pragma unroll
    for (int i = 0; i < 2; i++) {
      const int t = mt * 128 + wm * 32 + i * 16 + lr;
#pragma unroll
      for (int j = 0; j < 4; j++)
        *(uint2*)(Y + (size_t)t * 1024 + nt * 128 + wn * 64 + j * 16 + lg * 4) = pack4(y[i][j]);
    }
  }
}

DEV void phase_resid(const Params& p, int b, const bf16_t* A, int K, const bf16_t* Wt, unsigned char* ldsraw) {
  bf16_t* lds = (bf16_t*)ldsraw;
  for (int item = vblock(); item < 64 * 8 + 64; item += gridDim.x) {
    if (item >= 512) {
      const int lane = get_tid() & 63, wave = get_tid() >> 6, lr = lane & 15, lg = lane >> 4;
      const int n0 = (item - 512) * 16;
      f32x4* red = (f32x4*)ldsraw;
      const int ks = K >> 3;
      __syncthreads();
      red[wave * 64 + lane] = mini_gemm16(A + (size_t)112 * K, K, Wt + (size_t)n0 * K, K, wave * ks, ks, lane);
      __syncthreads();
      if (wave == 0) {
        f32x4 a = red[lane];
#pragma unroll
        for (int w = 1; w < 8; w++) a += red[w * 64 + lane];
        float4* d = (float4*)(hrow(p, b, 112 + lr) + n0 + lg * 4);
        float4 v = *d;
        v.x += a[0]; v.y += a[1]; v.z += a[2]; v.w += a[3];
        *d = v;
      }
      continue;
    }
    int nt, mt; tile_map(item, 64, 4, mt, nt); mt += 1;
    f32x4 acc[2][4];
#pragma unroll
    for (int i = 0; i < 2; i++)
#pragma unroll
      for (int j = 0; j < 4; j++) acc[i][j] = (f32x4){0.f, 0.f, 0.f, 0.f};
    gemm_acc<128, false>(acc, A + (size_t)mt * 128 * K, K, Wt + (size_t)nt * 128 * K, K, K, lds);
    const int tid = get_tid(), lane = tid & 63, wave = tid >> 6, wm = wave >> 1, wn = wave & 1; const int lr = lane & 15, lg = lane >> 4;
#pragma unroll
    for (int i = 0; i < 2; i++) {
      const int t = mt * 128 + wm * 32 + i * 16 + lr;
#pragma unroll
      for (int j = 0; j < 4; j++) {
        float4* d = (float4*)(hrow(p, b, t) + nt * 128 + wn * 64 + j * 16 + lg * 4);
        float4 v = *d;
        v.x += acc[i][j][0]; v.y += acc[i][j][1]; v.z += acc[i][j][2]; v.w += acc[i][j][3];
        *d = v;
      }
    }
  }
}

DEV void phase_F1(const Params& p, unsigned char* ldsraw) {
  unsigned char* ws = p.ws;
  bf16_t* lds = (bf16_t*)ldsraw;
  const bf16_t* HN = (const bf16_t*)(ws + OFF_HN);
  const bf16_t* WFI = (const bf16_t*)(ws + OFF_WFI);
  bf16_t* U = (bf16_t*)(ws + OFF_U);
  for (int item = vblock(); item < 33 * 22; item += gridDim.x) {
    int nt, mt; tile_map(item, 33, 2, mt, nt);
    f32x4 acc[4][8];
#pragma unroll
    for (int i = 0; i < 4; i++)
#pragma unroll
      for (int j = 0; j < 8; j++) acc[i][j] = (f32x4){0.f, 0.f, 0.f, 0.f};
    gemm256_acc(acc, HN + (size_t)mt * 256 * 1024, 1024, LT - mt * 256, WFI + (size_t)nt * 256 * 1024, 1024, 1024, lds);
    const int tid = get_tid(), lane = tid & 63, wave = tid >> 6, wm = wave >> 1, wn = wave & 1; const int lr = lane & 15, lg = lane >> 4;
#pragma unroll
    for (int i = 0; i < 4; i++) {
      const int t = mt * 256 + wm * 64 + i * 16 + lr;
      if (t < LT) {
        const float vm = (t >= 112) ? 1.f : 0.f;
#pragma unroll
        for (int j = 0; j < 8; j++) {
          f32x4 v = acc[i][j];
#pragma unroll
          for (int r = 0; r < 4; r++) v[r] *= vm;
          *(uint2*)(U + (size_t)t * 5632 + nt * 256 + wn * 128 + j * 16 + lg * 4) = pack4(v);
        }
      }
    }
  }
}

DEV void unpack8(const u32x4 v, float (&f)[8]) {
#pragma unroll
  for (int k = 0; k < 4; k++) { f[2 * k] = bf2f((bf16_t)(v[k] & 0xffff)); f[2 * k + 1] = bf2f((bf16_t)(v[k] >> 16)); }
}
DEV void phase_conv(const Params& p, int layer) {
  unsigned char* ws = p.ws;
  const bf16_t* U = (const bf16_t*)(ws + OFF_U);
  bf16_t* GF = (bf16_t*)(ws + OFF_GF);
  const float* cw = p.in[11] + (size_t)layer * 3 * 5632;
  const float* cbias = p.in[12] + (size_t)layer * 5632;
  for (int idx = get_bid() * NTHR + get_tid(); idx < (LT / 8) * 352; idx += gridDim.x * NTHR) {
    const int tb = idx / 352, c8 = (idx - tb * 352) * 8;
    const int t0 = tb * 8;
    float wg[3][8], wv[3][8], bg[8], bv[8];
#pragma unroll
    for (int k = 0; k < 8; k++) {
      bg[k] = cbias[c8 + k]; bv[k] = cbias[2816 + c8 + k];
#pragma unroll
      for (int j = 0; j < 3; j++) { wg[j][k] = cw[j * 5632 + c8 + k]; wv[j][k] = cw[j * 5632 + 2816 + c8 + k]; }
    }
    float g0[8], g1[8], v0[8], v1[8];
    if (t0 >= 2) {
      unpack8(*(const u32x4*)(U + (size_t)(t0 - 2) * 5632 + c8), g0);
      unpack8(*(const u32x4*)(U + (size_t)(t0 - 2) * 5632 + 2816 + c8), v0);
      unpack8(*(const u32x4*)(U + (size_t)(t0 - 1) * 5632 + c8), g1);
      unpack8(*(const u32x4*)(U + (size_t)(t0 - 1) * 5632 + 2816 + c8), v1);
    } else {
#pragma unroll
      for (int k = 0; k < 8; k++) { g0[k] = 0.f; g1[k] = 0.f; v0[k] = 0.f; v1[k] = 0.f; }
    }
#pragma unroll
    for (int tt = 0; tt < 8; tt++) {
      float g2[8], v2[8];
      unpack8(*(const u32x4*)(U + (size_t)(t0 + tt) * 5632 + c8), g2);
      unpack8(*(const u32x4*)(U + (size_t)(t0 + tt) * 5632 + 2816 + c8), v2);
      float og[8];
#pragma unroll
      for (int k = 0; k < 8; k++) {
        const float gg = bg[k] + wg[0][k] * g0[k] + wg[1][k] * g1[k] + wg[2][k] * g2[k];
        const float vv = bv[k] + wv[0][k] * v0[k] + wv[1][k] * v1[k] + wv[2][k] * v2[k];
        og[k] = silu_f(gg) * vv;
        g0[k] = g1[k]; g1[k] = g2[k]; v0[k] = v1[k]; v1[k] = v2[k];
      }
      u32x4 o;
      o[0] = pack2(og[0], og[1]); o[1] = pack2(og[2], og[3]); o[2] = pack2(og[4], og[5]); o[3] = pack2(og[6], og[7]);
      *(u32x4*)(GF + (size_t)(t0 + tt) * 2816 + c8) = o;
    }
  }
}

#define XB_TMO      128
#define XB_XCNT(j)  (256  + 64 * (j))
#define XB_XSUB(j)  (1280 + 64 * (j))
#define XB_XGEN(j)  (2304 + 64 * (j))
#define XB_TOP      3328
#define XB_TOPGEN   3392
#define XB_SPIN_CAP (1u << 18)
#define LAS __attribute__((address_space(3)))
DEV unsigned xb_ld(unsigned* p) { return __hip_atomic_load(p, __ATOMIC_RELAXED, __HIP_MEMORY_SCOPE_AGENT); }
DEV unsigned xb_add(unsigned* p, unsigned v) { return __hip_atomic_fetch_add(p, v, __ATOMIC_RELAXED, __HIP_MEMORY_SCOPE_AGENT); }
DEV unsigned xb_xcc_id() { return (unsigned)__builtin_amdgcn_s_getreg((3 << 11) | 20) & 0xFu; }
#define XB_SPIN(cond, bar) do { unsigned _sp = 0; while (cond) { __builtin_amdgcn_s_sleep(1); \
    if ((++_sp & 255u) == 0u) { if (xb_ld(&(bar)[XB_TMO])) break; if (_sp > XB_SPIN_CAP) { atomicAdd(&(bar)[XB_TMO], 1u); break; } } } } while (0)
struct XcdBarrier { unsigned* bar; unsigned x; volatile LAS unsigned* st; };
DEV XcdBarrier xcd_barrier_post(unsigned* bar, volatile LAS unsigned* st) {
  XcdBarrier b; b.bar = bar; b.x = xb_xcc_id(); b.st = st;
  if (threadIdx.x == 0) (void)xb_add(&bar[XB_XCNT(b.x)], 1u);
  return b;
}
DEV void xcd_barrier_complete(unsigned* bar, unsigned x, unsigned& nloc, unsigned& nx) {
  const unsigned G = gridDim.x;
  unsigned sum, cnt, mine, sp = 0u;
  for (;;) {
    sum = 0u; cnt = 0u; mine = 0u;
#pragma unroll
    for (unsigned j = 0; j < 16; ++j) { const unsigned c = xb_ld(&bar[XB_XCNT(j)]); sum += c; cnt += (c > 0u) ? 1u : 0u; mine = (j == x) ? c : mine; }
    if (sum == G) break;
    __builtin_amdgcn_s_sleep(1);
    if ((++sp & 255u) == 0u) { if (xb_ld(&bar[XB_TMO])) break; if (sp > XB_SPIN_CAP) { atomicAdd(&bar[XB_TMO], 1u); break; } }
  }
  nloc = mine > 0u ? mine : 1u; nx = cnt > 0u ? cnt : 1u;
}
DEV void xcd_barrier(const XcdBarrier& b) {
  asm volatile("s_waitcnt vmcnt(0)" ::: "memory");
  __syncthreads();
  if (threadIdx.x == 0) {
    unsigned* bar = b.bar;
    __builtin_amdgcn_s_waitcnt(0);
    unsigned nloc = b.st[0], nx = b.st[1];
    if (nloc == 0u) { xcd_barrier_complete(bar, b.x, nloc, nx); b.st[0] = nloc; b.st[1] = nx; }
    const unsigned old = xb_add(&bar[XB_XSUB(b.x)], 1u);
    const unsigned gen = old / nloc;
    if (old + 1u == (gen + 1u) * nloc) {
      __builtin_amdgcn_fence(__ATOMIC_RELEASE, "agent");
      asm volatile("s_waitcnt vmcnt(0)" ::: "memory");
      const unsigned og = xb_add(&bar[XB_TOP], 1u);
      const unsigned tg = og / nx;
      if (og + 1u == (tg + 1u) * nx) xb_add(&bar[XB_TOPGEN], 1u);
      else XB_SPIN(xb_ld(&bar[XB_TOPGEN]) == tg, bar);
      __builtin_amdgcn_fence(__ATOMIC_ACQUIRE, "agent");
      xb_add(&bar[XB_XGEN(b.x)], 1u);
      asm volatile("s_waitcnt vmcnt(0)" ::: "memory");
    } else {
      XB_SPIN(xb_ld(&bar[XB_XGEN(b.x)]) == gen, bar);
      __builtin_amdgcn_fence(__ATOMIC_ACQUIRE, "agent");
      asm volatile("s_waitcnt vmcnt(0)" ::: "memory");
    }
  }
  __syncthreads();
}

__global__ void __launch_bounds__(NTHR) fwd_megakernel(Params p) {
  extern __shared__ __attribute__((aligned(16))) unsigned char lds[];
  cg::grid_group grid = cg::this_grid();
  volatile LAS unsigned* xst = (volatile LAS unsigned*)(lds + LDS_BYTES - 12);
  if (threadIdx.x == 0) { xst[0] = 0u; xst[1] = 0u; }
  __syncthreads();
  (void)xcd_barrier_post((unsigned*)(p.ws + OFF_XBAR), xst);
#define GRID_SYNC() do { XcdBarrier xb_; xb_.bar = (unsigned*)(p.ws + OFF_XBAR); xb_.x = xb_xcc_id(); \
    xb_.st = (volatile LAS unsigned*)(lds + LDS_BYTES - 12); xcd_barrier(xb_); } while (0)
  grid.sync();
  unsigned char* ws = p.ws;
  phase_init(p);
  phase_convert(p, 0, lds);
  GRID_SYNC();
  for (int layer = 0; layer < 2; layer++) {
    if (layer == 1) { phase_convert(p, 1, lds); GRID_SYNC(); }
    for (int b = 0; b < 2; b++) {
      phase_norm(p, b, p.in[2] + layer * 1024, (bf16_t*)(ws + OFF_HN));
      GRID_SYNC();
      phase_projA(p, layer, lds);
      GRID_SYNC();
      phase_U(p, lds);
      GRID_SYNC();
      phase_scan(p);
      GRID_SYNC();
      phase_O(p, layer, layer * 2 + b, lds);
      GRID_SYNC();
      phase_G(p, lds);
      GRID_SYNC();
      phase_Y(p, lds);
      GRID_SYNC();
      phase_resid(p, b, (const bf16_t*)(ws + OFF_Y), 1024, (const bf16_t*)(ws + OFF_WO), lds);
      GRID_SYNC();
      phase_norm(p, b, p.in[9] + layer * 1024, (bf16_t*)(ws + OFF_HN));
      GRID_SYNC();
      phase_F1(p, lds);
      GRID_SYNC();
      phase_conv(p, layer);
      GRID_SYNC();
      phase_resid(p, b, (const bf16_t*)(ws + OFF_GF), DFF, (const bf16_t*)(ws + OFF_WFO), lds);
      GRID_SYNC();
    }
  }
  phase_final(p);
}

extern "C" void kernel_launch(void* const* d_in, const int* in_sizes, int n_in, void* d_out, int out_size,
                              void* d_ws, size_t ws_size, hipStream_t stream) {
  static int grid_blocks = 0;
  if (grid_blocks == 0) {
    if (n_in != 15 || ws_size < OFF_END) {
      fprintf(stderr, "kernel_launch: need 15 inputs and %zu bytes of workspace, got %d and %zu\n", (size_t)OFF_END, n_in, ws_size);
      grid_blocks = -1; return;
    }
    int dev = 0, cus = 0, per_cu = 0;
    hipGetDevice(&dev);
    hipDeviceGetAttribute(&cus, hipDeviceAttributeMultiprocessorCount, dev);
    if (hipFuncSetAttribute((const void*)fwd_megakernel, hipFuncAttributeMaxDynamicSharedMemorySize, LDS_BYTES) != hipSuccess) {
      fprintf(stderr, "kernel_launch: hipFuncSetAttribute failed\n"); grid_blocks = -1; return;
    }
    hipOccupancyMaxActiveBlocksPerMultiprocessor(&per_cu, (const void*)fwd_megakernel, NTHR, LDS_BYTES);
    if (per_cu < 1) per_cu = 1;
    if (per_cu > 1) per_cu = 1;
    grid_blocks = cus * per_cu;
  }
  if (grid_blocks < 0) return;
  hipMemsetAsync((char*)d_ws + OFF_CTR, 0, 256 + XBAR_BYTES, stream);
  Params p{};
  for (int i = 0; i < 15; i++) p.in[i] = (const float*)d_in[i];
  p.out = (float*)d_out;
  p.ws = (unsigned char*)d_ws;
  void* args[] = {&p};
  hipError_t e = hipLaunchCooperativeKernel((const void*)fwd_megakernel, dim3(grid_blocks), dim3(NTHR), args, LDS_BYTES, stream);
  if (e != hipSuccess) fprintf(stderr, "cooperative launch failed: %s (grid %d)\n", hipGetErrorString(e), grid_blocks);
}
```

Before: 5.452 ms.

## Precompute per-batch mixer norms, retile Y/resid GEMMs to 256 rows, batch weight conversion

The workspace HN buffer now holds one normalized activation per batch. The layer-0 mixer RMSNorm is fused into the init pass, and the layer-1 mixer norms for both batches run alongside the weight conversion. This removes one norm phase and one grid barrier per batch iteration. The Y and residual GEMMs move from 128-row tiles to a templated 256x128 gemm256 path, and weight transpose-conversion now processes four tiles per block with loads issued before the LDS writes. Shuffles switch to explicit ds_bpermute. The cost is extra workspace, more registers in the larger tiles, and fewer work items for load balancing.

```diff
diff --git a/kernel.hip b/kernel.hip
--- a/kernel.hip
+++ b/kernel.hip
@@ -28,7 +28,7 @@
 constexpr size_t OFF_WFO = OFF_WFI + (size_t)5632 * 1024 * 2;
 constexpr size_t OFF_H = OFF_WFO + (size_t)1024 * 2816 * 2;
 constexpr size_t OFF_HN = OFF_H + (size_t)2 * 128 * 1024 * 4;
-constexpr size_t OFF_R128 = OFF_HN + SZ_ACT;
+constexpr size_t OFF_R128 = OFF_HN + 2 * SZ_ACT;
 constexpr size_t OFF_R64 = OFF_R128 + (size_t)LT * 64 * 8;
 constexpr size_t OFF_CTR = OFF_R64 + (size_t)LT * 32 * 8;
 constexpr size_t OFF_XBAR = OFF_CTR + 256;
@@ -66,6 +66,8 @@
 
 DEV int get_tid() { int t = threadIdx.x; asm volatile("" : "+v"(t)); return t; }
 DEV int get_bid() { int b = blockIdx.x; asm volatile("" : "+s"(b)); return b; }
+DEV float shfl_xor_l(float v, int m, int lane) { return __int_as_float(__builtin_amdgcn_ds_bpermute((lane ^ m) << 2, __float_as_int(v))); }
+DEV float shfl_l(float v, int srclane) { return __int_as_float(__builtin_amdgcn_ds_bpermute(srclane << 2, __float_as_int(v))); }
 DEV float* hrow(const Params& p, int b, int t) {
   return (t < 128) ? (float*)(p.ws + OFF_H) + (size_t)(b * 128 + t) * 1024 : p.out + ((size_t)b * 8192 + (t - 128)) * 1024;
 }
@@ -159,15 +161,16 @@
 #undef LSTORE
 }
 
-DEV void gemm256_compute(f32x4 (&acc)[4][8], const bf16_t* as, const bf16_t* bs) {
-  constexpr int LS = 72;
+template <int BN>
+DEV void gemm256_compute(f32x4 (&acc)[4][BN / 32], const bf16_t* as, const bf16_t* bs) {
+  constexpr int LS = 72, NJ = BN / 32;
 #pragma unroll
   for (int ks = 0; ks < 2; ks++) {
     bf16x8 a[4];
 #pragma unroll
     for (int i = 0; i < 4; i++) a[i] = *(const bf16x8*)(as + i * 16 * LS + ks * 32);
 #pragma unroll
-    for (int j = 0; j < 8; j++) {
+    for (int j = 0; j < NJ; j++) {
       bf16x8 bb = *(const bf16x8*)(bs + j * 16 * LS + ks * 32);
 #pragma unroll
       for (int i = 0; i < 4; i++) acc[i][j] = MFMA(bb, a[i], acc[i][j]);
@@ -175,13 +178,14 @@
   }
 }
 
-DEV void gemm256_acc(f32x4 (&acc)[4][8], const bf16_t* __restrict__ A, int lda, int m_valid,
+template <int BN>
+DEV void gemm256_acc(f32x4 (&acc)[4][BN / 32], const bf16_t* __restrict__ A, int lda, int m_valid,
                      const bf16_t* __restrict__ Bt, int ldb, int K, bf16_t* lds) {
-  constexpr int LS = 72, T_SZ = 256 * LS;
+  constexpr int LS = 72, A_SZ = 256 * LS, B_SZ = BN * LS, NB = BN / 64;
   const int tid = get_tid(), lane = tid & 63, wave = tid >> 6, wm = wave >> 1, wn = wave & 1;
   const int lr = lane & 15, lg = lane >> 4;
   bf16_t* As = lds;
-  bf16_t* Bs = lds + 2 * T_SZ;
+  bf16_t* Bs = lds + 2 * A_SZ;
   const int crow = tid >> 3, ckc = (tid & 7) * 8;
   const bf16_t* ga0 = A + (size_t)min(crow, m_valid - 1) * lda + ckc;
   const bf16_t* ga1 = A + (size_t)min(crow + 64, m_valid - 1) * lda + ckc;
@@ -196,20 +200,24 @@
   ra3 = *(const u32x4*)(ga3 + (k0));                                     \
   rb0 = *(const u32x4*)(gb + (k0));                                      \
   rb1 = *(const u32x4*)(gb + (size_t)64 * ldb + (k0));                   \
-  rb2 = *(const u32x4*)(gb + (size_t)128 * ldb + (k0));                  \
-  rb3 = *(const u32x4*)(gb + (size_t)192 * ldb + (k0));
+  if (NB == 4) {                                                         \
+    rb2 = *(const u32x4*)(gb + (size_t)128 * ldb + (k0));                \
+    rb3 = *(const u32x4*)(gb + (size_t)192 * ldb + (k0));                \
+  }
 #define LSTORE(buf)                                                      \
-  *(u32x4*)(As + (buf) * T_SZ + crow * LS + ckc) = ra0;                  \
-  *(u32x4*)(As + (buf) * T_SZ + (crow + 64) * LS + ckc) = ra1;           \
-  *(u32x4*)(As + (buf) * T_SZ + (crow + 128) * LS + ckc) = ra2;          \
-  *(u32x4*)(As + (buf) * T_SZ + (crow + 192) * LS + ckc) = ra3;          \
-  *(u32x4*)(Bs + (buf) * T_SZ + crow * LS + ckc) = rb0;                  \
-  *(u32x4*)(Bs + (buf) * T_SZ + (crow + 64) * LS + ckc) = rb1;           \
-  *(u32x4*)(Bs + (buf) * T_SZ + (crow + 128) * LS + ckc) = rb2;          \
-  *(u32x4*)(Bs + (buf) * T_SZ + (crow + 192) * LS + ckc) = rb3;
+  *(u32x4*)(As + (buf) * A_SZ + crow * LS + ckc) = ra0;                  \
+  *(u32x4*)(As + (buf) * A_SZ + (crow + 64) * LS + ckc) = ra1;           \
+  *(u32x4*)(As + (buf) * A_SZ + (crow + 128) * LS + ckc) = ra2;          \
+  *(u32x4*)(As + (buf) * A_SZ + (crow + 192) * LS + ckc) = ra3;          \
+  *(u32x4*)(Bs + (buf) * B_SZ + crow * LS + ckc) = rb0;                  \
+  *(u32x4*)(Bs + (buf) * B_SZ + (crow + 64) * LS + ckc) = rb1;           \
+  if (NB == 4) {                                                         \
+    *(u32x4*)(Bs + (buf) * B_SZ + (crow + 128) * LS + ckc) = rb2;        \
+    *(u32x4*)(Bs + (buf) * B_SZ + (crow + 192) * LS + ckc) = rb3;        \
+  }
   const int nk = K / 64;
   const int aoff = (wm * 64 + lr) * LS + lg * 8;
-  const int boff = (wn * 128 + lr) * LS + lg * 8;
+  const int boff = (wn * (BN / 2) + lr) * LS + lg * 8;
   GLOAD(0)
   __syncthreads();
   LSTORE(0)
@@ -222,59 +230,89 @@
       const int kn = (kt + 2 < nk) ? kt + 2 : nk - 1;
       GLOAD(kn * 64)
     }
-    gemm256_compute(acc, As + cur * T_SZ + aoff, Bs + cur * T_SZ + boff);
+    gemm256_compute<BN>(acc, As + cur * A_SZ + aoff, Bs + cur * B_SZ + boff);
     __syncthreads();
   }
 #undef GLOAD
 #undef LSTORE
 }
 
-DEV void tconv_tile(const float* __restrict__ src, int K, int N, bf16_t* __restrict__ dst, int tk, int tn, float* tile) {
+DEV void tconv_tiles4(const float* __restrict__ src, int K, int N, bf16_t* __restrict__ dst, int idx0, int ntn, float* tile) {
   const int tid = get_tid();
   const int r = tid >> 4, c4 = (tid & 15) * 4;
-#pragma unroll
-  for (int i = 0; i < 2; i++) {
-    const int rr = r + i * 32;
-    float4 v = *(const float4*)(src + (size_t)(tk * 64 + rr) * N + tn * 64 + c4);
-    tile[rr * 65 + c4 + 0] = v.x; tile[rr * 65 + c4 + 1] = v.y; tile[rr * 65 + c4 + 2] = v.z; tile[rr * 65 + c4 + 3] = v.w;
-  }
+  float4 v[4][2];
+#pragma unroll
+  for (int u = 0; u < 4; u++) {
+    const int idx = idx0 + u, tk = idx / ntn, tn = idx - tk * ntn;
+#pragma unroll
+    for (int i = 0; i < 2; i++) v[u][i] = *(const float4*)(src + (size_t)(tk * 64 + r + i * 32) * N + tn * 64 + c4);
+  }
+  __syncthreads();
+#pragma unroll
+  for (int u = 0; u < 4; u++)
+#pragma unroll
+    for (int i = 0; i < 2; i++) {
+      float* t = tile + u * (64 * 65) + (r + i * 32) * 65 + c4;
+      t[0] = v[u][i].x; t[1] = v[u][i].y; t[2] = v[u][i].z; t[3] = v[u][i].w;
+    }
   __syncthreads();
   const int n = tid >> 3, k8 = (tid & 7) * 8;
-  uint4 o;
-  o.x = pack2(tile[(k8 + 0) * 65 + n], tile[(k8 + 1) * 65 + n]);
-  o.y = pack2(tile[(k8 + 2) * 65 + n], tile[(k8 + 3) * 65 + n]);
-  o.z = pack2(tile[(k8 + 4) * 65 + n], tile[(k8 + 5) * 65 + n]);
-  o.w = pack2(tile[(k8 + 6) * 65 + n], tile[(k8 + 7) * 65 + n]);
-  *(uint4*)(dst + (size_t)(tn * 64 + n) * K + tk * 64 + k8) = o;
-  __syncthreads();
+#pragma unroll
+  for (int u = 0; u < 4; u++) {
+    const int idx = idx0 + u, tk = idx / ntn, tn = idx - tk * ntn;
+    const float* t = tile + u * (64 * 65);
+    u32x4 o;
+    o[0] = pack2(t[(k8 + 0) * 65 + n], t[(k8 + 1) * 65 + n]);
+    o[1] = pack2(t[(k8 + 2) * 65 + n], t[(k8 + 3) * 65 + n]);
+    o[2] = pack2(t[(k8 + 4) * 65 + n], t[(k8 + 5) * 65 + n]);
+    o[3] = pack2(t[(k8 + 6) * 65 + n], t[(k8 + 7) * 65 + n]);
+    *(u32x4*)(dst + (size_t)(tn * 64 + n) * K + tk * 64 + k8) = o;
+  }
 }
 
 DEV void phase_convert(const Params& p, int layer, unsigned char* lds) {
   unsigned char* ws = p.ws;
   float* tile = (float*)lds;
-  for (int item = get_bid(); item < 6464; item += gridDim.x) {
-    const float* src; bf16_t* dst; int K, N, idx;
-    if (item < 3328) { idx = item; src = p.in[3] + (size_t)layer * 1024 * INW; K = 1024; N = INW; dst = (bf16_t*)(ws + OFF_WIN); }
-    else if (item < 3328 + 768) { idx = item - 3328; int br = idx >> 8; idx &= 255; src = p.in[4] + ((size_t)layer * 3 + br) * 1024 * 1024; K = 1024; N = 1024; dst = (bf16_t*)(ws + OFF_WB) + (size_t)br * 1024 * 1024; }
-    else if (item < 3328 + 1024) { idx = item - 4096; src = p.in[5] + (size_t)layer * 1024 * 1024; K = 1024; N = 1024; dst = (bf16_t*)(ws + OFF_WO); }
-    else if (item < 4352 + 1408) { idx = item - 4352; src = p.in[10] + (size_t)layer * 1024 * 5632; K = 1024; N = 5632; dst = (bf16_t*)(ws + OFF_WFI); }
-    else { idx = item - 5760; src = p.in[13] + (size_t)layer * 2816 * 1024; K = 2816; N = 1024; dst = (bf16_t*)(ws + OFF_WFO); }
-    const int ntn = N / 64;
-    tconv_tile(src, K, N, dst, idx / ntn, idx % ntn, tile);
+  for (int g = get_bid(); g < 1616; g += gridDim.x) {
+    const float* src; bf16_t* dst; int K, N, gi;
+    if (g < 832) { gi = g; src = p.in[3] + (size_t)layer * 1024 * INW; K = 1024; N = INW; dst = (bf16_t*)(ws + OFF_WIN); }
+    else if (g < 832 + 192) { gi = g - 832; const int br = gi >> 6; gi &= 63; src = p.in[4] + ((size_t)layer * 3 + br) * 1024 * 1024; K = 1024; N = 1024; dst = (bf16_t*)(ws + OFF_WB) + (size_t)br * 1024 * 1024; }
+    else if (g < 1088) { gi = g - 1024; src = p.in[5] + (size_t)layer * 1024 * 1024; K = 1024; N = 1024; dst = (bf16_t*)(ws + OFF_WO); }
+    else if (g < 1440) { gi = g - 1088; src = p.in[10] + (size_t)layer * 1024 * 5632; K = 1024; N = 5632; dst = (bf16_t*)(ws + OFF_WFI); }
+    else { gi = g - 1440; src = p.in[13] + (size_t)layer * 2816 * 1024; K = 2816; N = 1024; dst = (bf16_t*)(ws + OFF_WFO); }
+    tconv_tiles4(src, K, N, dst, gi * 4, N / 64, (float*)tile);
   }
 }
 
 DEV void phase_init(const Params& p) {
   unsigned char* ws = p.ws;
   const int gt = get_bid() * NTHR + get_tid(), gs = gridDim.x * NTHR;
-  for (int idx = gt; idx < 2 * LT * 256; idx += gs) {
-    const int row = idx >> 8, c4 = (idx & 255) * 4;
-    const int b = row / LT, t = row - b * LT;
-    float4 v;
-    if (t < 112) v = make_float4(0.f, 0.f, 0.f, 0.f);
-    else if (t < 128) v = *(const float4*)(p.in[1] + (size_t)(t - 112) * 1024 + c4);
-    else v = *(const float4*)(p.in[0] + ((size_t)b * 8192 + (t - 128)) * 1024 + c4);
-    *(float4*)(hrow(p, b, t) + c4) = v;
+  {
+    const int lane = get_tid() & 63, wave = get_tid() >> 6;
+    const float* g = p.in[2];
+    for (int row = get_bid() * 8 + wave; row < 2 * LT; row += gridDim.x * 8) {
+      const int b = row / LT, t = row - b * LT;
+      float4 v[4]; float ss = 0.f;
+#pragma unroll
+      for (int k = 0; k < 4; k++) {
+        const int c4 = k * 256 + lane * 4;
+        if (t < 112) v[k] = make_float4(0.f, 0.f, 0.f, 0.f);
+        else if (t < 128) v[k] = *(const float4*)(p.in[1] + (size_t)(t - 112) * 1024 + c4);
+        else v[k] = *(const float4*)(p.in[0] + ((size_t)b * 8192 + (t - 128)) * 1024 + c4);
+        *(float4*)(hrow(p, b, t) + c4) = v[k];
+        ss += v[k].x * v[k].x + v[k].y * v[k].y + v[k].z * v[k].z + v[k].w * v[k].w;
+      }
+#pragma unroll
+      for (int o = 1; o < 64; o <<= 1) ss += shfl_xor_l(ss, o, lane);
+      const float rs = rsqrtf(ss * (1.f / 1024.f) + 1e-6f);
+      bf16_t* dst = (bf16_t*)(ws + OFF_HN) + (size_t)b * LT * 1024 + (size_t)t * 1024;
+#pragma unroll
+      for (int k = 0; k < 4; k++) {
+        float4 gg = *(const float4*)(g + k * 256 + lane * 4);
+        uint2 o; o.x = pack2(v[k].x * rs * gg.x, v[k].y * rs * gg.y); o.y = pack2(v[k].z * rs * gg.z, v[k].w * rs * gg.w);
+        *(uint2*)(dst + k * 256 + lane * 4) = o;
+      }
+    }
   }
   float2* R128 = (float2*)(ws + OFF_R128);
   float2* R64 = (float2*)(ws + OFF_R64);
@@ -300,7 +338,7 @@
 #pragma unroll
     for (int k = 0; k < 4; k++) { v[k] = *(const float4*)(src + k * 256 + lane * 4); ss += v[k].x * v[k].x + v[k].y * v[k].y + v[k].z * v[k].z + v[k].w * v[k].w; }
 #pragma unroll
-    for (int o = 1; o < 64; o <<= 1) ss += __shfl_xor(ss, o);
+    for (int o = 1; o < 64; o <<= 1) ss += shfl_xor_l(ss, o, lane);
     const float rs = rsqrtf(ss * (1.f / 1024.f) + 1e-6f);
 #pragma unroll
     for (int k = 0; k < 4; k++) {
@@ -320,7 +358,7 @@
 #pragma unroll
     for (int k = 0; k < 4; k++) { v[k] = *(const float4*)(src + k * 256 + lane * 4); ss += v[k].x * v[k].x + v[k].y * v[k].y + v[k].z * v[k].z + v[k].w * v[k].w; }
 #pragma unroll
-    for (int o = 1; o < 64; o <<= 1) ss += __shfl_xor(ss, o);
+    for (int o = 1; o < 64; o <<= 1) ss += shfl_xor_l(ss, o, lane);
     const float rs = rsqrtf(ss * (1.f / 1024.f) + 1e-6f);
 #pragma unroll
     for (int k = 0; k < 4; k++) {
@@ -337,10 +375,10 @@
 }
 DEV int vblock() { const int b = get_bid(), G = (int)gridDim.x; return ((G & 7) == 0) ? (b & 7) * (G >> 3) + (b >> 3) : b; }
 
-DEV void phase_projA(const Params& p, int layer, unsigned char* ldsraw) {
+DEV void phase_projA(const Params& p, int layer, int b, unsigned char* ldsraw) {
   unsigned char* ws = p.ws;
   bf16_t* lds = (bf16_t*)ldsraw;
-  const bf16_t* HN = (const bf16_t*)(ws + OFF_HN);
+  const bf16_t* HN = (const bf16_t*)(ws + OFF_HN) + (size_t)b * LT * 1024;
   const bf16_t* WIN = (const bf16_t*)(ws + OFF_WIN);
   const float2* R128 = (const float2*)(ws + OFF_R128);
   const float2* R64 = (const float2*)(ws + OFF_R64);
@@ -683,8 +721,8 @@
       for (int j = 0; j < 8; j++)
 #pragma unroll
         for (int r = 0; r < 4; r++) mx = fmaxf(mx, s[i][j][r]);
-      mx = fmaxf(mx, __shfl_xor(mx, 16));
-      mx = fmaxf(mx, __shfl_xor(mx, 32));
+      mx = fmaxf(mx, shfl_xor_l(mx, 16, lane));
+      mx = fmaxf(mx, shfl_xor_l(mx, 32, lane));
       const float mold = i == 0 ? mrun0 : mrun1;
       const float mnew = fmaxf(mold, mx);
       al[i] = ex2(mold - mnew);
@@ -700,7 +738,7 @@
       for (int i = 0; i < 2; i++) {
         float ao[4];
 #pragma unroll
-        for (int r = 0; r < 4; r++) ao[r] = __shfl(al[i], lg * 4 + r);
+        for (int r = 0; r < 4; r++) ao[r] = shfl_l(al[i], lg * 4 + r);
 #pragma unroll
         for (int je = 0; je < 8; je++)
 #pragma unroll
@@ -736,12 +774,12 @@
 #pragma unroll
   for (int i = 0; i < 2; i++) {
     float l = i == 0 ? lrun0 : lrun1;
-    l += __shfl_xor(l, 16);
-    l += __shfl_xor(l, 32);
+    l += shfl_xor_l(l, 16, lane);
+    l += shfl_xor_l(l, 32, lane);
     const float inv = l > 0.f ? 1.f / l : 0.f;
 #pragma unroll
     for (int r = 0; r < 4; r++) {
-      const float ir = __shfl(inv, lg * 4 + r);
+      const float ir = shfl_l(inv, lg * 4 + r);
 #pragma unroll
       for (int je = 0; je < 8; je++) o[i][je][r] *= ir;
     }
@@ -773,7 +811,7 @@
 #pragma unroll
       for (int r = 0; r < 4; r++) {
         float s2 = ss[r];
-        s2 += __shfl_xor(s2, 1); s2 += __shfl_xor(s2, 2); s2 += __shfl_xor(s2, 4); s2 += __shfl_xor(s2, 8);
+        s2 += shfl_xor_l(s2, 1, lane); s2 += shfl_xor_l(s2, 2, lane); s2 += shfl_xor_l(s2, 4, lane); s2 += shfl_xor_l(s2, 8, lane);
         ss[r] = rsqrtf(s2 * (1.f / 128.f) + 1e-6f) * (1.f - li);
       }
 #pragma unroll
@@ -892,8 +930,8 @@
     for (int j = 0; j < 8; j++)
 #pragma unroll
       for (int r = 0; r < 4; r++) ss += o[i][j][r] * o[i][j][r];
-    ss += __shfl_xor(ss, 16);
-    ss += __shfl_xor(ss, 32);
+    ss += shfl_xor_l(ss, 16, lane);
+    ss += shfl_xor_l(ss, 32, lane);
     if (lg == 0) RED[(wm * 32 + i * 16 + lr) * 2 + wn] = ss;
   }
   __syncthreads();
@@ -1055,8 +1093,8 @@
     for (int j = 0; j < 4; j++)
 #pragma unroll
       for (int r = 0; r < 4; r++) ss += o[i][j][r] * o[i][j][r];
-    ss += __shfl_xor(ss, 16);
-    ss += __shfl_xor(ss, 32);
+    ss += shfl_xor_l(ss, 16, lane);
+    ss += shfl_xor_l(ss, 32, lane);
     if (lg == 0) RED[(wm * 32 + i * 16 + lr) * 2 + wn] = ss;
   }
   __syncthreads();
@@ -1097,10 +1135,10 @@
   }
 }
 
-DEV void phase_G(const Params& p, unsigned char* ldsraw) {
+DEV void phase_G(const Params& p, int b, unsigned char* ldsraw) {
   unsigned char* ws = p.ws;
   bf16_t* lds = (bf16_t*)ldsraw;
-  const bf16_t* HN = (const bf16_t*)(ws + OFF_HN);
+  const bf16_t* HN = (const bf16_t*)(ws + OFF_HN) + (size_t)b * LT * 1024;
   const bf16_t* WIN = (const bf16_t*)(ws + OFF_WIN);
   for (int item = vblock(); item < 33 * 20; item += gridDim.x) {
     int nt, mt; tile_map(item, 33, 4, mt, nt);
@@ -1113,7 +1151,7 @@
     for (int i = 0; i < 4; i++)
 #pragma unroll
       for (int j = 0; j < 8; j++) acc[i][j] = (f32x4){0.f, 0.f, 0.f, 0.f};
-    gemm256_acc(acc, HN + (size_t)mt * 256 * 1024, 1024, LT - mt * 256, WIN + (size_t)n0 * 1024, 1024, 1024, lds);
+    gemm256_acc<256>(acc, HN + (size_t)mt * 256 * 1024, 1024, LT - mt * 256, WIN + (size_t)n0 * 1024, 1024, 1024, lds);
     const int tid = get_tid(), lane = tid & 63, wave = tid >> 6, wm = wave >> 1, wn = wave & 1; const int lr = lane & 15, lg = lane >> 4;
 #pragma unroll
     for (int i = 0; i < 4; i++) {
@@ -1160,10 +1198,10 @@
   const bf16_t* WB = (const bf16_t*)(ws + OFF_WB);
   const bf16_t* G = (const bf16_t*)(ws + OFF_G);
   bf16_t* Y = (bf16_t*)(ws + OFF_Y);
-  for (int item = vblock(); item < 64 * 8 + 64; item += gridDim.x) {
-    if (item >= 512) {
+  for (int item = vblock(); item < 32 * 8 + 64; item += gridDim.x) {
+    if (item >= 256) {
       const int lane = get_tid() & 63, wave = get_tid() >> 6, lr = lane & 15, lg = lane >> 4;
-      const int n0 = (item - 512) * 16;
+      const int n0 = (item - 256) * 16;
       f32x4* red = (f32x4*)ldsraw;
       __syncthreads();
 #pragma unroll 1
@@ -1189,25 +1227,26 @@
       }
       continue;
     }
-    int nt, mt; tile_map(item, 64, 4, mt, nt); mt += 1;
-    f32x4 y[2][4];
-#pragma unroll
-    for (int i = 0; i < 2; i++)
+    int nt, mt; tile_map(item, 32, 4, mt, nt);
+    const int row0 = 128 + mt * 256;
+    f32x4 y[4][4];
+#pragma unroll
+    for (int i = 0; i < 4; i++)
 #pragma unroll
       for (int j = 0; j < 4; j++) y[i][j] = (f32x4){0.f, 0.f, 0.f, 0.f};
 #pragma unroll 1
     for (int br = 0; br < 3; br++) {
-      const bf16_t* Ab = (const bf16_t*)(ws + (br == 0 ? OFF_ORET : (br == 1 ? OFF_OHG : OFF_ODA))) + (size_t)mt * 128 * 1024;
-      f32x4 acc[2][4];
-#pragma unroll
-      for (int i = 0; i < 2; i++)
+      const bf16_t* Ab = (const bf16_t*)(ws + (br == 0 ? OFF_ORET : (br == 1 ? OFF_OHG : OFF_ODA))) + (size_t)row0 * 1024;
+      f32x4 acc[4][4];
+#pragma unroll
+      for (int i = 0; i < 4; i++)
 #pragma unroll
         for (int j = 0; j < 4; j++) acc[i][j] = (f32x4){0.f, 0.f, 0.f, 0.f};
-      gemm_acc<128, false>(acc, Ab, 1024, WB + ((size_t)br * 1024 + nt * 128) * 1024, 1024, 1024, lds);
+      gemm256_acc<128>(acc, Ab, 1024, 256, WB + ((size_t)br * 1024 + nt * 128) * 1024, 1024, 1024, lds);
       const int tid = get_tid(), lane = tid & 63, wave = tid >> 6, wm = wave >> 1, wn = wave & 1; const int lr = lane & 15, lg = lane >> 4;
 #pragma unroll
-      for (int i = 0; i < 2; i++) {
-        const int t = mt * 128 + wm * 32 + i * 16 + lr;
+      for (int i = 0; i < 4; i++) {
+        const int t = row0 + wm * 64 + i * 16 + lr;
 #pragma unroll
         for (int j = 0; j < 4; j++) {
           uint2 gv = *(const uint2*)(G + (size_t)t * 3072 + br * 1024 + nt * 128 + wn * 64 + j * 16 + lg * 4);
@@ -1220,8 +1259,8 @@
     }
     const int tid = get_tid(), lane = tid & 63, wave = tid >> 6, wm = wave >> 1, wn = wave & 1; const int lr = lane & 15, lg = lane >> 4;
 #pragma unroll
-    for (int i = 0; i < 2; i++) {
-      const int t = mt * 128 + wm * 32 + i * 16 + lr;
+    for (int i = 0; i < 4; i++) {
+      const int t = row0 + wm * 64 + i * 16 + lr;
 #pragma unroll
       for (int j = 0; j < 4; j++)
         *(uint2*)(Y + (size_t)t * 1024 + nt * 128 + wn * 64 + j * 16 + lg * 4) = pack4(y[i][j]);
@@ -1231,10 +1270,10 @@
 
 DEV void phase_resid(const Params& p, int b, const bf16_t* A, int K, const bf16_t* Wt, unsigned char* ldsraw) {
   bf16_t* lds = (bf16_t*)ldsraw;
-  for (int item = vblock(); item < 64 * 8 + 64; item += gridDim.x) {
-    if (item >= 512) {
+  for (int item = vblock(); item < 32 * 8 + 64; item += gridDim.x) {
+    if (item >= 256) {
       const int lane = get_tid() & 63, wave = get_tid() >> 6, lr = lane & 15, lg = lane >> 4;
-      const int n0 = (item - 512) * 16;
+      const int n0 = (item - 256) * 16;
       f32x4* red = (f32x4*)ldsraw;
       const int ks = K >> 3;
       __syncthreads();
@@ -1251,17 +1290,18 @@
       }
       continue;
     }
-    int nt, mt; tile_map(item, 64, 4, mt, nt); mt += 1;
-    f32x4 acc[2][4];
-#pragma unroll
-    for (int i = 0; i < 2; i++)
+    int nt, mt; tile_map(item, 32, 4, mt, nt);
+    const int row0 = 128 + mt * 256;
+    f32x4 acc[4][4];
+#pragma unroll
+    for (int i = 0; i < 4; i++)
 #pragma unroll
       for (int j = 0; j < 4; j++) acc[i][j] = (f32x4){0.f, 0.f, 0.f, 0.f};
-    gemm_acc<128, false>(acc, A + (size_t)mt * 128 * K, K, Wt + (size_t)nt * 128 * K, K, K, lds);
+    gemm256_acc<128>(acc, A + (size_t)row0 * K, K, 256, Wt + (size_t)nt * 128 * K, K, K, lds);
     const int tid = get_tid(), lane = tid & 63, wave = tid >> 6, wm = wave >> 1, wn = wave & 1; const int lr = lane & 15, lg = lane >> 4;
 #pragma unroll
-    for (int i = 0; i < 2; i++) {
-      const int t = mt * 128 + wm * 32 + i * 16 + lr;
+    for (int i = 0; i < 4; i++) {
+      const int t = row0 + wm * 64 + i * 16 + lr;
 #pragma unroll
       for (int j = 0; j < 4; j++) {
         float4* d = (float4*)(hrow(p, b, t) + nt * 128 + wn * 64 + j * 16 + lg * 4);
@@ -1273,10 +1313,10 @@
   }
 }
 
-DEV void phase_F1(const Params& p, unsigned char* ldsraw) {
+DEV void phase_F1(const Params& p, int b, unsigned char* ldsraw) {
   unsigned char* ws = p.ws;
   bf16_t* lds = (bf16_t*)ldsraw;
-  const bf16_t* HN = (const bf16_t*)(ws + OFF_HN);
+  const bf16_t* HN = (const bf16_t*)(ws + OFF_HN) + (size_t)b * LT * 1024;
   const bf16_t* WFI = (const bf16_t*)(ws + OFF_WFI);
   bf16_t* U = (bf16_t*)(ws + OFF_U);
   for (int item = vblock(); item < 33 * 22; item += gridDim.x) {
@@ -1286,7 +1326,7 @@
     for (int i = 0; i < 4; i++)
 #pragma unroll
       for (int j = 0; j < 8; j++) acc[i][j] = (f32x4){0.f, 0.f, 0.f, 0.f};
-    gemm256_acc(acc, HN + (size_t)mt * 256 * 1024, 1024, LT - mt * 256, WFI + (size_t)nt * 256 * 1024, 1024, 1024, lds);
+    gemm256_acc<256>(acc, HN + (size_t)mt * 256 * 1024, 1024, LT - mt * 256, WFI + (size_t)nt * 256 * 1024, 1024, 1024, lds);
     const int tid = get_tid(), lane = tid & 63, wave = tid >> 6, wm = wave >> 1, wn = wave & 1; const int lr = lane & 15, lg = lane >> 4;
 #pragma unroll
     for (int i = 0; i < 4; i++) {
@@ -1431,11 +1471,16 @@
   phase_convert(p, 0, lds);
   GRID_SYNC();
   for (int layer = 0; layer < 2; layer++) {
-    if (layer == 1) { phase_convert(p, 1, lds); GRID_SYNC(); }
+    if (layer == 1) {
+      phase_convert(p, 1, lds);
+#pragma unroll 1
+      for (int bb = 0; bb < 2; bb++)
+        phase_norm(p, bb, p.in[2] + 1024, (bf16_t*)(ws + OFF_HN) + (size_t)bb * LT * 1024);
+      GRID_SYNC();
+    }
     for (int b = 0; b < 2; b++) {
-      phase_norm(p, b, p.in[2] + layer * 1024, (bf16_t*)(ws + OFF_HN));
-      GRID_SYNC();
-      phase_projA(p, layer, lds);
+      bf16_t* HNb = (bf16_t*)(ws + OFF_HN) + (size_t)b * LT * 1024;
+      phase_projA(p, layer, b, lds);
       GRID_SYNC();
       phase_U(p, lds);
       GRID_SYNC();
@@ -1443,15 +1488,15 @@
       GRID_SYNC();
       phase_O(p, layer, layer * 2 + b, lds);
       GRID_SYNC();
-      phase_G(p, lds);
+      phase_G(p, b, lds);
       GRID_SYNC();
       phase_Y(p, lds);
       GRID_SYNC();
       phase_resid(p, b, (const bf16_t*)(ws + OFF_Y), 1024, (const bf16_t*)(ws + OFF_WO), lds);
       GRID_SYNC();
-      phase_norm(p, b, p.in[9] + layer * 1024, (bf16_t*)(ws + OFF_HN));
+      phase_norm(p, b, p.in[9] + layer * 1024, HNb);
       GRID_SYNC();
-      phase_F1(p, lds);
+      phase_F1(p, b, lds);
       GRID_SYNC();
       phase_conv(p, layer);
       GRID_SYNC();
```

Result: faster. 5.323 ms (-2.4%).
